# Optimization experiments

Measured on AMD Instinct MI355X. Metric: run time of the kernel, lower is better.

The kernel has to match this reference:

```python
"""One inference step of a 2-layer hybrid causal decoder trunk, for a prompt group and a sample group sharing all weights.

Layer pattern (trunk layer index l, residual stream shared by all sub-layers):
  even l: x += W_o_ab @ concat(A(h), B(h)),  h = RMSNorm(x), one combined projection h @ w_in_ab -> [qA | kA | vA | uB | vB]
          A = sliding-window (128) grouped-query attention, QK-norm, T5 relative-position bias, per-head sinks
          B = chunked (128) gMLP spatial gating: u * (W_s v + b), W_s causal 128x128 per channel group
  odd l:  x += W_o_c @ (RMSNorm_head(HGRN2(q, f, i)) * sigmoid(g)),  one combined projection -> [q | f | i | g]
  every l: x += SwiGLU(RMSNorm(x))

Inputs:
  x_prompt   (BATCH, SEQ, D_MODEL)            positions 0..SEQ-1
  x_sample   (DEC_BATCH, DEC_SEQ, D_MODEL)    positions PAST_LEN..PAST_LEN+DEC_SEQ-1
  cache_k, cache_v (N_AB_LAYERS, DEC_BATCH, min(WINDOW, PAST_LEN), A_KV_HEADS, A_HEAD_DIM)
             last window rows of keys (after QK-norm) / values of mixer A
  state_hgrn (N_C_LAYERS, DEC_BATCH, C_HEADS, C_KEY_DIM, C_VAL_DIM)  HGRN2 matrix state
  followed by the weights.
Output tuple:
  y_prompt          (BATCH, SEQ, D_MODEL)
  y_sample          (DEC_BATCH, DEC_SEQ, D_MODEL)
  new_k_prompt      (N_AB_LAYERS, BATCH, min(WINDOW, SEQ), A_KV_HEADS, A_HEAD_DIM)
  new_v_prompt      (N_AB_LAYERS, BATCH, min(WINDOW, SEQ), A_KV_HEADS, A_HEAD_DIM)
  new_k_sample      (N_AB_LAYERS, DEC_BATCH, min(WINDOW, PAST_LEN), A_KV_HEADS, A_HEAD_DIM)
  new_v_sample      (N_AB_LAYERS, DEC_BATCH, min(WINDOW, PAST_LEN), A_KV_HEADS, A_HEAD_DIM)
  gmlp_v_prompt     (N_AB_LAYERS, BATCH, rows of final chunk (=128), B_WIDTH)
  gmlp_v_sample     (N_AB_LAYERS, DEC_BATCH, DEC_SEQ, B_WIDTH)   v rows of the new chunk
  state_hgrn_prompt (N_C_LAYERS, BATCH, C_HEADS, C_KEY_DIM, C_VAL_DIM)
  state_hgrn_sample (N_C_LAYERS, DEC_BATCH, C_HEADS, C_KEY_DIM, C_VAL_DIM)
"""
import math
import jax, jax.numpy as jnp
from jax import lax

D_MODEL = 1024
BATCH = 4
SEQ = 4096
DEPTH = 2
DEC_BATCH = 128
DEC_SEQ = 1
PAST_LEN = 8192

N_AB_LAYERS = (DEPTH + 1) // 2
N_C_LAYERS = DEPTH // 2
A_HEADS = 8
A_KV_HEADS = 2
A_HEAD_DIM = 64
A_GROUP = A_HEADS // A_KV_HEADS
WINDOW = 128
ATTN_SCALE = A_HEAD_DIM ** -0.5
NUM_BUCKETS = 32
MAX_DISTANCE = 128
A_Q = A_HEADS * A_HEAD_DIM
A_KV = A_KV_HEADS * A_HEAD_DIM
B_GROUPS = 8
B_GROUP_DIM = 64
B_WIDTH = B_GROUPS * B_GROUP_DIM
B_CHUNK = 128
AB_IN = A_Q + 2 * A_KV + 2 * B_WIDTH
AB_MIX = A_Q + B_WIDTH
C_HEADS = 8
C_KEY_DIM = 128
C_VAL_DIM = D_MODEL // C_HEADS
C_F = C_HEADS * C_KEY_DIM
C_V = C_HEADS * C_VAL_DIM
C_IN = 2 * C_F + 2 * C_V
C_CHUNK = 32
D_FF = ((8 * D_MODEL + 767) // 768) * 256
EPS = 1e-6


def _rms(x, g):
    xf = x.astype(jnp.float32)
    y = xf * lax.rsqrt(jnp.mean(xf * xf, axis=-1, keepdims=True) + EPS)
    return (y * g.astype(jnp.float32)).astype(x.dtype)


def _layernorm(x, g, b):
    xf = x.astype(jnp.float32)
    xc = xf - jnp.mean(xf, axis=-1, keepdims=True)
    y = xc * lax.rsqrt(jnp.mean(xc * xc, axis=-1, keepdims=True) + EPS)
    return (y * g.astype(jnp.float32) + b.astype(jnp.float32)).astype(x.dtype)


def _t5_bucket(dist):
    max_exact = NUM_BUCKETS // 2
    d = jnp.maximum(dist, 0)
    dl = jnp.maximum(d, 1).astype(jnp.float32)
    large = max_exact + (jnp.log(dl / max_exact) / math.log(MAX_DISTANCE / max_exact)
                         * (NUM_BUCKETS - max_exact)).astype(jnp.int32)
    large = jnp.minimum(large, NUM_BUCKETS - 1)
    return jnp.where(d < max_exact, d, large)


def _band_bias(dist, ok, rel_bias):
    ok = ok & (dist >= 0) & (dist < WINDOW)
    tab = rel_bias.astype(jnp.float32)[_t5_bucket(dist)]
    tab = jnp.moveaxis(tab, -1, -3)
    b = jnp.where(ok[..., None, :, :], tab, -jnp.inf)
    return b.reshape(b.shape[:-3] + (A_KV_HEADS, A_GROUP) + b.shape[-2:])


def _sink_attend(q, k, v, bias, sink):
    s = jnp.einsum('...qhgd,...khd->...hgqk', q, k, preferred_element_type=jnp.float32) * ATTN_SCALE + bias
    sk = jnp.broadcast_to(sink.astype(jnp.float32).reshape(A_KV_HEADS, A_GROUP, 1, 1), s.shape[:-1] + (1,))
    p = jax.nn.softmax(jnp.concatenate([s, sk], axis=-1), axis=-1)[..., :-1]
    return jnp.einsum('...hgqk,...khd->...qhgd', p.astype(v.dtype), v)


def _ab_project(h, w_in, q_norm, k_norm):
    bn, L = h.shape[:2]
    z = h @ w_in
    q, k, v, zu, zv = jnp.split(z, [A_Q, A_Q + A_KV, A_Q + 2 * A_KV, A_Q + 2 * A_KV + B_WIDTH], axis=-1)
    q = _rms(q.reshape(bn, L, A_HEADS, A_HEAD_DIM), q_norm)
    k = _rms(k.reshape(bn, L, A_KV_HEADS, A_HEAD_DIM), k_norm)
    v = v.reshape(bn, L, A_KV_HEADS, A_HEAD_DIM)
    return q, k, v, zu, zv


def _swa_prompt(q, k, v, rel_bias, sink):
    bn, L = q.shape[:2]
    nb = L // WINDOW
    qb = q.reshape(bn, nb, WINDOW, A_KV_HEADS, A_GROUP, A_HEAD_DIM)

    def band(x):
        xp = jnp.pad(x, ((0, 0), (WINDOW, 0), (0, 0), (0, 0))).reshape(bn, nb + 1, WINDOW, A_KV_HEADS, A_HEAD_DIM)
        return jnp.concatenate([xp[:, :-1], xp[:, 1:]], axis=2)

    qi = jnp.arange(WINDOW)
    kj = jnp.arange(2 * WINDOW)
    dist = qi[:, None] + WINDOW - kj[None, :]
    kpos = jnp.arange(nb)[:, None] * WINDOW - WINDOW + kj[None, :]
    bias = _band_bias(dist, (kpos >= 0)[:, None, :], rel_bias)
    o = _sink_attend(qb, band(k), band(v), bias, sink)
    return o.reshape(bn, L, A_Q)


def _swa_step(q, k_new, v_new, cache_k, cache_v, rel_bias, sink):
    bn, L = q.shape[:2]
    wb = cache_k.shape[1]
    k_all = jnp.concatenate([cache_k.astype(k_new.dtype), k_new], axis=1)
    v_all = jnp.concatenate([cache_v.astype(v_new.dtype), v_new], axis=1)
    qpos = PAST_LEN + jnp.arange(L)
    kpos = PAST_LEN - wb + jnp.arange(wb + L)
    bias = _band_bias(qpos[:, None] - kpos[None, :], (kpos >= 0)[None, :], rel_bias)
    o = _sink_attend(q.reshape(bn, L, A_KV_HEADS, A_GROUP, A_HEAD_DIM), k_all, v_all, bias, sink)
    return o.reshape(bn, L, A_Q), k_all[:, L:], v_all[:, L:]


def _chunk_gmlp(zu, zv, ln_g, ln_b, w_s, b_s):
    bn, L = zu.shape[:2]
    u = jax.nn.gelu(zu, approximate=False)
    v = _layernorm(jax.nn.gelu(zv, approximate=False), ln_g, ln_b)
    nc = -(-L // B_CHUNK)
    pad = nc * B_CHUNK - L
    vp = jnp.pad(v, ((0, 0), (0, pad), (0, 0))).reshape(bn, nc, B_CHUNK, B_GROUPS, B_GROUP_DIM)
    w = jnp.where(jnp.tril(jnp.ones((B_CHUNK, B_CHUNK), bool)), w_s, 0.0).astype(v.dtype)
    s = jnp.einsum('gts,bcsgd->bctgd', w, vp) + b_s.T.astype(v.dtype)[:, :, None]
    s = s.reshape(bn, nc * B_CHUNK, B_WIDTH)[:, :L]
    open_start = ((L - 1) // B_CHUNK) * B_CHUNK
    return u * s, v[:, open_start:]


def _hgrn2_scan(q, fl, i, lb, s0):
    bn, L = q.shape[:2]
    f = lb + (1.0 - lb) * jax.nn.sigmoid(fl.astype(jnp.float32))
    g = jnp.log(f)
    kk = 1.0 - f
    c = min(C_CHUNK, L)
    nc = -(-L // c)
    pad = nc * c - L

    def chunks(x):
        x = jnp.pad(x.astype(jnp.float32), ((0, 0), (0, pad), (0, 0), (0, 0)))
        return x.reshape(bn, nc, c, x.shape[2], x.shape[3]).transpose(1, 0, 3, 2, 4)

    mask = jnp.tril(jnp.ones((c, c), bool))[:, :, None]

    def step(S, xs):
        qc, kc, vc, gc = xs
        b = jnp.cumsum(gc, axis=2)
        o = jnp.einsum('bhtd,bhde->bhte', qc * jnp.exp(b), S)
        decay = jnp.exp(jnp.where(mask, b[:, :, :, None, :] - b[:, :, None, :, :], -jnp.inf))
        att = jnp.einsum('bhtd,bhsd,bhtsd->bhts', qc, kc, decay)
        o = o + jnp.einsum('bhts,bhse->bhte', att, vc)
        b_last = b[:, :, -1:, :]
        S = jnp.exp(b_last[:, :, 0, :])[..., None] * S + jnp.einsum('bhsd,bhse->bhde', kc * jnp.exp(b_last - b), vc)
        return S, o

    S, o = lax.scan(step, s0.astype(jnp.float32), (chunks(q), chunks(kk), chunks(i), chunks(g)))
    o = o.transpose(1, 0, 3, 2, 4).reshape(bn, nc * c, q.shape[2], i.shape[3])[:, :L]
    return o, S


def _hgrn_mixer(h, w_in, lb_l, out_norm, w_out, s0):
    bn, L = h.shape[:2]
    z = h @ w_in
    q, fl, i, gt = jnp.split(z, [C_F, 2 * C_F, 2 * C_F + C_V], axis=-1)
    o, S = _hgrn2_scan(q.reshape(bn, L, C_HEADS, C_KEY_DIM), fl.reshape(bn, L, C_HEADS, C_KEY_DIM),
                       i.reshape(bn, L, C_HEADS, C_VAL_DIM), lb_l.reshape(C_HEADS, C_KEY_DIM), s0)
    o = _rms(o.astype(h.dtype), out_norm) * jax.nn.sigmoid(gt).reshape(bn, L, C_HEADS, C_VAL_DIM)
    return o.reshape(bn, L, C_V) @ w_out, S


def _ffn(x, g, w_gate, w_up, w_down):
    h = _rms(x, g)
    return x + (jax.nn.silu(h @ w_gate) * (h @ w_up)) @ w_down


def setup_inputs(seed: int = 0) -> dict:
    key = jax.random.key(seed)
    ks = jax.random.split(key, 24)

    def nrm(k, shape, scale):
        return scale * jax.random.normal(k, shape, jnp.float32)

    wbuf = min(WINDOW, PAST_LEN)
    return {
        'x_prompt': nrm(ks[0], (BATCH, SEQ, D_MODEL), 1.0),
        'x_sample': nrm(ks[1], (DEC_BATCH, DEC_SEQ, D_MODEL), 1.0),
        'cache_k': nrm(ks[2], (N_AB_LAYERS, DEC_BATCH, wbuf, A_KV_HEADS, A_HEAD_DIM), 1.0),
        'cache_v': nrm(ks[3], (N_AB_LAYERS, DEC_BATCH, wbuf, A_KV_HEADS, A_HEAD_DIM), 1.0),
        'state_hgrn': nrm(ks[4], (N_C_LAYERS, DEC_BATCH, C_HEADS, C_KEY_DIM, C_VAL_DIM), 0.5),
        'norm_mix': 1.0 + nrm(ks[5], (DEPTH, D_MODEL), 0.05),
        'norm_ffn': 1.0 + nrm(ks[6], (DEPTH, D_MODEL), 0.05),
        'w_in_ab': nrm(ks[7], (N_AB_LAYERS, D_MODEL, AB_IN), D_MODEL ** -0.5),
        'w_out_ab': nrm(ks[8], (N_AB_LAYERS, AB_MIX, D_MODEL), AB_MIX ** -0.5),
        'q_norm': 1.0 + nrm(ks[9], (N_AB_LAYERS, A_HEAD_DIM), 0.05),
        'k_norm': 1.0 + nrm(ks[10], (N_AB_LAYERS, A_HEAD_DIM), 0.05),
        'attn_sink': nrm(ks[11], (N_AB_LAYERS, A_HEADS), 0.5),
        'rel_bias': nrm(ks[12], (NUM_BUCKETS, A_HEADS), 0.5),
        'gmlp_ln_g': 1.0 + nrm(ks[13], (N_AB_LAYERS, B_WIDTH), 0.05),
        'gmlp_ln_b': nrm(ks[14], (N_AB_LAYERS, B_WIDTH), 0.02),
        'gmlp_w_s': nrm(ks[15], (N_AB_LAYERS, B_GROUPS, B_CHUNK, B_CHUNK), B_CHUNK ** -0.5),
        'gmlp_b_s': 1.0 + nrm(ks[16], (N_AB_LAYERS, B_GROUPS, B_CHUNK), 0.1),
        'w_in_c': nrm(ks[17], (N_C_LAYERS, D_MODEL, C_IN), D_MODEL ** -0.5),
        'c_lower_bounds': nrm(ks[18], (DEPTH, C_F), 0.1),
        'c_out_norm': 1.0 + nrm(ks[19], (N_C_LAYERS, C_VAL_DIM), 0.05),
        'w_out_c': nrm(ks[20], (N_C_LAYERS, C_V, D_MODEL), C_V ** -0.5),
        'w_gate': nrm(ks[21], (DEPTH, D_MODEL, D_FF), D_MODEL ** -0.5),
        'w_up': nrm(ks[22], (DEPTH, D_MODEL, D_FF), D_MODEL ** -0.5),
        'w_down': nrm(ks[23], (DEPTH, D_FF, D_MODEL), D_FF ** -0.5),
    }


def reference(x_prompt, x_sample, cache_k, cache_v, state_hgrn,
              norm_mix, norm_ffn, w_in_ab, w_out_ab, q_norm, k_norm, attn_sink, rel_bias,
              gmlp_ln_g, gmlp_ln_b, gmlp_w_s, gmlp_b_s,
              w_in_c, c_lower_bounds, c_out_norm, w_out_c,
              w_gate, w_up, w_down):
    lb = jax.nn.softmax(c_lower_bounds.astype(jnp.float32), axis=0)
    lb = jnp.cumsum(lb, axis=0) - lb[0:1]

    xp, xs = x_prompt, x_sample
    kp_l, vp_l, ks_l, vs_l = [], [], [], []
    gvp_l, gvs_l, sp_l, ss_l = [], [], [], []
    for l in range(DEPTH):
        j = l // 2
        hp = _rms(xp, norm_mix[l])
        hs = _rms(xs, norm_mix[l])
        if l % 2 == 0:
            q, k, v, zu, zv = _ab_project(hp, w_in_ab[j], q_norm[j], k_norm[j])
            a = _swa_prompt(q, k, v, rel_bias, attn_sink[j])
            b, gv = _chunk_gmlp(zu, zv, gmlp_ln_g[j], gmlp_ln_b[j], gmlp_w_s[j], gmlp_b_s[j])
            xp = xp + jnp.concatenate([a, b], axis=-1) @ w_out_ab[j]
            nwin = min(WINDOW, k.shape[1])
            kp_l.append(k[:, -nwin:])
            vp_l.append(v[:, -nwin:])
            gvp_l.append(gv)
            q, k, v, zu, zv = _ab_project(hs, w_in_ab[j], q_norm[j], k_norm[j])
            a, kw, vw = _swa_step(q, k, v, cache_k[j], cache_v[j], rel_bias, attn_sink[j])
            b, gv = _chunk_gmlp(zu, zv, gmlp_ln_g[j], gmlp_ln_b[j], gmlp_w_s[j], gmlp_b_s[j])
            xs = xs + jnp.concatenate([a, b], axis=-1) @ w_out_ab[j]
            ks_l.append(kw)
            vs_l.append(vw)
            gvs_l.append(gv)
        else:
            s0 = jnp.zeros((xp.shape[0], C_HEADS, C_KEY_DIM, C_VAL_DIM), jnp.float32)
            o, s = _hgrn_mixer(hp, w_in_c[j], lb[l], c_out_norm[j], w_out_c[j], s0)
            xp = xp + o
            sp_l.append(s.astype(xp.dtype))
            o, s = _hgrn_mixer(hs, w_in_c[j], lb[l], c_out_norm[j], w_out_c[j], state_hgrn[j])
            xs = xs + o
            ss_l.append(s.astype(state_hgrn.dtype))
        xp = _ffn(xp, norm_ffn[l], w_gate[l], w_up[l], w_down[l])
        xs = _ffn(xs, norm_ffn[l], w_gate[l], w_up[l], w_down[l])

    new_k_prompt = jnp.stack(kp_l)
    new_v_prompt = jnp.stack(vp_l)
    new_k_sample = jnp.stack(ks_l)
    new_v_sample = jnp.stack(vs_l)
    gmlp_v_prompt = jnp.stack(gvp_l)
    gmlp_v_sample = jnp.stack(gvs_l)
    state_hgrn_prompt = jnp.stack(sp_l)
    state_hgrn_sample = jnp.stack(ss_l)
    return (xp, xs, new_k_prompt, new_v_prompt, new_k_sample, new_v_sample,
            gmlp_v_prompt, gmlp_v_sample, state_hgrn_prompt, state_hgrn_sample)
```

## Files before the change

### kernel.hip

```cpp
#include <hip/hip_runtime.h>
#include <math.h>
#include <stdint.h>
#include <cstdio>

#define LAS __attribute__((address_space(3)))
typedef unsigned short bf16_t;
typedef short bf16x8 __attribute__((ext_vector_type(8)));
typedef float f32x4 __attribute__((ext_vector_type(4)));
typedef float f32x2 __attribute__((ext_vector_type(2)));
typedef unsigned u32x4 __attribute__((ext_vector_type(4)));
typedef unsigned u32x2 __attribute__((ext_vector_type(2)));

namespace fk {
constexpr int DM = 1024, SEQ = 4096, NBATCH = 4, DEC = 128;
constexpr int MP = NBATCH * SEQ, MTOT = MP + DEC, MPAD = 16640;
constexpr int N_INAB = 1792, FF = 2816, N_GU = 2 * FF, N_INC = 4096;
constexpr float EPS = 1e-6f;
constexpr float LOG2E = 1.4426950408889634f;
#ifndef NSEG_
#define NSEG_ 8
#endif
constexpr int NSEG = NSEG_, SEGLEN = SEQ / NSEG, CH = 32;

constexpr size_t MiB = 1u << 20;
constexpr size_t WS_CTL = 0, CTL_BYTES = MiB;
constexpr size_t SZ_INAB = (size_t)N_INAB * DM * 2, SZ_SQ = (size_t)DM * DM * 2, SZ_GU = (size_t)N_GU * DM * 2, SZ_DN = (size_t)DM * FF * 2, SZ_INC = (size_t)N_INC * DM * 2;
constexpr size_t WS_W_INAB = 1 * MiB, WS_W_OUTAB = WS_W_INAB + SZ_INAB, WS_W_GU0 = WS_W_OUTAB + SZ_SQ, WS_W_DN0 = WS_W_GU0 + SZ_GU;
constexpr size_t WS_W_INC = WS_W_DN0 + SZ_DN, WS_W_OUTC = WS_W_INC + SZ_INC, WS_W_GU1 = WS_W_OUTC + SZ_SQ, WS_W_DN1 = WS_W_GU1 + SZ_GU;
constexpr size_t WS_WTRIL = WS_W_DN1 + SZ_DN;
constexpr size_t WS_SMALL = 50 * MiB;
constexpr size_t WS_SS = WS_SMALL;
constexpr size_t WS_LNS = WS_SS + (size_t)MPAD * 16 * 4;
constexpr size_t WS_BIAS2 = WS_LNS + (size_t)MPAD * 16 * 4;
constexpr size_t WS_LBT = WS_BIAS2 + 8 * 128 * 4;
constexpr size_t WS_ATOT = WS_LBT + 1024 * 4;
constexpr size_t WS_A = 53 * MiB;
constexpr size_t A_BYTES = (size_t)MPAD * DM * 2;
constexpr size_t WS_B = WS_A + A_BYTES;
constexpr size_t WS_END = WS_B + 5 * A_BYTES;
static_assert(WS_WTRIL + 8 * 128 * 128 * 2 <= WS_SMALL && WS_ATOT + 256 * 128 * 4 <= WS_A && WS_END <= 256 * MiB, "ws map");
constexpr size_t WS_SLOC = WS_W_INAB;
static_assert(WS_SLOC + (size_t)256 * 128 * 128 * 4 <= WS_W_INC, "sloc overlay");
constexpr size_t B_Q0 = 0, B_K0 = B_Q0 + (size_t)MPAD * 512 * 2, B_V0 = B_K0 + (size_t)MPAD * 128 * 2, B_U0 = B_V0 + (size_t)MPAD * 128 * 2, B_GV0 = B_U0 + (size_t)MPAD * 512 * 2;
constexpr size_t B_XB = 0, B_HID = A_BYTES;
static_assert(B_GV0 + (size_t)MPAD * 512 * 2 <= 5 * A_BYTES && B_HID + (size_t)MPAD * FF * 2 <= 5 * A_BYTES, "B map");
constexpr int CW_BAR = 4096;

constexpr int RING_BYTES = 131072, MISC_OFF = RING_BYTES + 320, LDS_BYTES = 147456;

typedef __bf16 bf16x2_t __attribute__((ext_vector_type(2)));
__device__ __forceinline__ unsigned cvt_pk_bf16(float lo, float hi) { const f32x2 v = {lo, hi}; const bf16x2_t b = __builtin_convertvector(v, bf16x2_t); return __builtin_bit_cast(unsigned, b); }
__device__ __forceinline__ bf16_t f2bf(float f) { return (bf16_t)(cvt_pk_bf16(f, 0.f) & 0xffffu); }
__device__ __forceinline__ float bf2f(unsigned u) { return __uint_as_float(u << 16); }
__device__ __forceinline__ float bflo(unsigned w) { return __uint_as_float(w << 16); }
__device__ __forceinline__ float bfhi(unsigned w) { return __uint_as_float(w & 0xffff0000u); }
__device__ __forceinline__ unsigned short f2h(float f) { _Float16 h = (_Float16)f; return __builtin_bit_cast(unsigned short, h); }
__device__ __forceinline__ float h2f(unsigned short u) { return (float)__builtin_bit_cast(_Float16, u); }
__device__ __forceinline__ float ex2(float x) { return __builtin_amdgcn_exp2f(x); }
__device__ __forceinline__ float sigm(float x) { return __builtin_amdgcn_rcpf(1.f + ex2(-x * LOG2E)); }
__device__ __forceinline__ float wsum(float v) {
#pragma unroll
    for (int o = 1; o < 64; o <<= 1) v += __shfl_xor(v, o);
    return v;
}
__device__ __forceinline__ float wmax(float v) {
#pragma unroll
    for (int o = 1; o < 64; o <<= 1) v = fmaxf(v, __shfl_xor(v, o));
    return v;
}
__device__ __forceinline__ f32x2 gelu_pk(f32x2 v) {
    const f32x2 av = __builtin_elementwise_abs(v), d = av * 0.2316418882f + 1.0f;
    f32x2 t; t.x = __builtin_amdgcn_rcpf(d.x); t.y = __builtin_amdgcn_rcpf(d.y);
    f32x2 q = t * 0.5307027145f + (-0.7265760135f); q = q * t + 0.7107068705f; q = q * t + (-0.142248368f); q = q * t + 0.127414796f; q = q * t;
    const f32x2 s = (v * v) * (-0.72134752044f);
    f32x2 e; e.x = ex2(s.x); e.y = ex2(s.y);
    const f32x2 m = v * (q * e), r = v - m;
    f32x2 o; o.x = v.x < 0.f ? m.x : r.x; o.y = v.y < 0.f ? m.y : r.y; return o;
}
__device__ __forceinline__ f32x4 gelu4(f32x4 v) { f32x2 a = gelu_pk((f32x2){v[0], v[1]}), b = gelu_pk((f32x2){v[2], v[3]}); return (f32x4){a.x, a.y, b.x, b.y}; }
__device__ __forceinline__ u32x4 pack8(f32x4 a, f32x4 b) { u32x4 w; w.x = cvt_pk_bf16(a[0], a[1]); w.y = cvt_pk_bf16(a[2], a[3]); w.z = cvt_pk_bf16(b[0], b[1]); w.w = cvt_pk_bf16(b[2], b[3]); return w; }
__device__ __forceinline__ u32x2 pack4(f32x4 a) { u32x2 w; w.x = cvt_pk_bf16(a[0], a[1]); w.y = cvt_pk_bf16(a[2], a[3]); return w; }
__device__ __forceinline__ f32x4 mfma16(bf16x8 a, bf16x8 b, f32x4 c) { return __builtin_amdgcn_mfma_f32_16x16x32_bf16(a, b, c, 0, 0, 0); }

__device__ __constant__ int T5B[128] = {0, 1, 2, 3, 4, 5, 6, 7, 8, 9, 10, 11, 12, 13, 14, 15, 16, 16, 16, 17, 17, 18, 18, 18, 19, 19, 19, 20, 20, 20, 20, 21, 21, 21, 21, 22, 22, 22, 22, 22, 23, 23, 23, 23, 23, 23, 24, 24, 24, 24, 24, 24, 25, 25, 25, 25, 25, 25, 25, 26, 26, 26, 26, 26, 26, 26, 26, 27, 27, 27, 27, 27, 27, 27, 27, 27, 27, 28, 28, 28, 28, 28, 28, 28, 28, 28, 28, 29, 29, 29, 29, 29, 29, 29, 29, 29, 29, 29, 29, 30, 30, 30, 30, 30, 30, 30, 30, 30, 30, 30, 30, 30, 30, 31, 31, 31, 31, 31, 31, 31, 31, 31, 31, 31, 31, 31, 31, 31};

#define XB_TMO      128
#define XB_XCNT(j)  (256  + 64 * (j))
#define XB_XSUB(j)  (1280 + 64 * (j))
#define XB_XGEN(j)  (2304 + 64 * (j))
#define XB_TOP      3328
#define XB_TOPGEN   3392
#define XCD_BAR_WORDS 3456
#define XB_SPIN_CAP (1u << 18)
__device__ __forceinline__ unsigned xb_ld(unsigned* p)              { return __hip_atomic_load(p, __ATOMIC_RELAXED, __HIP_MEMORY_SCOPE_AGENT); }
__device__ __forceinline__ unsigned xb_add(unsigned* p, unsigned v) { return __hip_atomic_fetch_add(p, v, __ATOMIC_RELAXED, __HIP_MEMORY_SCOPE_AGENT); }
__device__ __forceinline__ unsigned xb_xcc_id() { return (unsigned)__builtin_amdgcn_s_getreg((3 << 11) | 20) & 0xFu; }
#define XB_SPIN(cond, bar) do { unsigned _sp = 0; while (cond) { __builtin_amdgcn_s_sleep(1); \
    if ((++_sp & 255u) == 0u) { if (xb_ld(&(bar)[XB_TMO])) break; if (_sp > XB_SPIN_CAP) { atomicAdd(&(bar)[XB_TMO], 1u); break; } } } } while (0)
struct XcdBarrier { unsigned* bar; unsigned x; volatile LAS unsigned* st; };
__device__ __forceinline__ XcdBarrier xcd_barrier_post(unsigned* bar, volatile LAS unsigned* st) {
    XcdBarrier b; b.bar = bar; b.x = xb_xcc_id(); b.st = st;
    if (threadIdx.x == 0) (void)xb_add(&bar[XB_XCNT(b.x)], 1u);
    return b;
}
__device__ __forceinline__ void xcd_barrier_complete(unsigned* bar, unsigned x, unsigned& nloc, unsigned& nx) {
    const unsigned G = gridDim.x * gridDim.y * gridDim.z;
    unsigned sum, cnt, mine, sp = 0u;
    for (;;) {
        sum = 0u; cnt = 0u; mine = 0u;
#pragma unroll
        for (unsigned j = 0; j < 16; ++j) { const unsigned c = xb_ld(&bar[XB_XCNT(j)]); sum += c; cnt += (c > 0u) ? 1u : 0u; mine = (j == x) ? c : mine; }
        if (sum == G) break;
        __builtin_amdgcn_s_sleep(1);
        if ((++sp & 255u) == 0u) { if (xb_ld(&bar[XB_TMO])) break; if (sp > XB_SPIN_CAP) { atomicAdd(&bar[XB_TMO], 1u); break; } }
    }
    nloc = mine > 0u ? mine : 1u; nx = cnt > 0u ? cnt : 1u;
}
__device__ __forceinline__ void xcd_barrier(const XcdBarrier& b) {
    asm volatile("s_waitcnt vmcnt(0)" ::: "memory");
    __syncthreads();
    if (threadIdx.x == 0) {
        unsigned* bar = b.bar;
        __builtin_amdgcn_s_waitcnt(0);
        unsigned nloc = b.st[0], nx = b.st[1];
        if (nloc == 0u) { xcd_barrier_complete(bar, b.x, nloc, nx); b.st[0] = nloc; b.st[1] = nx; }
        const unsigned old = xb_add(&bar[XB_XSUB(b.x)], 1u);
        const unsigned gen = old / nloc;
        if (old + 1u == (gen + 1u) * nloc) {
            __builtin_amdgcn_fence(__ATOMIC_RELEASE, "agent");
            asm volatile("s_waitcnt vmcnt(0)" ::: "memory");
            const unsigned og = xb_add(&bar[XB_TOP], 1u);
            const unsigned tg = og / nx;
            if (og + 1u == (tg + 1u) * nx) xb_add(&bar[XB_TOPGEN], 1u);
            else XB_SPIN(xb_ld(&bar[XB_TOPGEN]) == tg, bar);
            __builtin_amdgcn_fence(__ATOMIC_ACQUIRE, "agent");
            xb_add(&bar[XB_XGEN(b.x)], 1u);
            asm volatile("s_waitcnt vmcnt(0)" ::: "memory");
        } else {
            XB_SPIN(xb_ld(&bar[XB_XGEN(b.x)]) == gen, bar);
            __builtin_amdgcn_fence(__ATOMIC_ACQUIRE, "agent");
            asm volatile("s_waitcnt vmcnt(0)" ::: "memory");
        }
    }
    __syncthreads();
}

constexpr int BM = 256, BK = 64, HALF = 128, HTB = HALF * BK * 2, NXCD = 8, WGM = 8;
__host__ __device__ __forceinline__ int lds_byte(int r, int c) { const int st = (r >> 4) * 2 + (c >> 5), rr = r & 15, cc = c & 31, ob = rr * 64 + cc * 2; return st * 1024 + (ob ^ (((ob >> 9) & 1) << 5)); }
__host__ __device__ __forceinline__ void stage_rc(int b, int& R, int& C) { const int st = b / 1024, sb = b % 1024, swz = sb ^ (((sb >> 9) & 1) << 5); R = (st >> 1) * 16 + swz / 64; C = (st & 1) * 32 + (swz % 64) / 2; }
struct Unit { int pm, pn; };
struct Gemm { const bf16_t* A; const bf16_t* Bt; int M, N, K; };
struct StaticOrder {
    int nM, nN, nwg, G, c;
    __device__ void init(int M, int N, int G_, int c_) { nM = M / BM; nN = N / BM; nwg = nM * nN; G = G_; c = c_; }
    __device__ bool next(int i, Unit& u) const {
        const long L = (long)i * G + c; if (L >= nwg) return false;
        int wgid = (int)L; { const int q = nwg / NXCD, r = nwg % NXCD, xcd = wgid % NXCD, off = wgid / NXCD; wgid = (xcd < r ? xcd * (q + 1) : r * (q + 1) + (xcd - r) * q) + off; }
        const int nig = WGM * nN, gid = wgid / nig, fm = gid * WGM, gsz = (nM - fm) < WGM ? (nM - fm) : WGM;
        u.pm = fm + ((wgid % nig) % gsz); u.pn = (wgid % nig) / gsz; return true;
    }
};

template <class Epi, bool ALIGN_EPI>
__device__ __forceinline__ void gemm_phase(LAS unsigned char* lds, const Gemm g, const StaticOrder& S, const Epi& E) {
    const int tid = threadIdx.x, wid = __builtin_amdgcn_readfirstlane(tid >> 6), lane = tid & 63, wr = wid >> 2, wc = wid & 3, fr = lane & 15, fq = lane >> 4;
    const int K = g.K, nt = K / BK;
    unsigned voff[2];
#pragma unroll
    for (int i = 0; i < 2; ++i) { int R, C; stage_rc(tid * 16 + i * 8192, R, C); voff[i] = (unsigned)(R * K + C) * 2u; }
    const size_t kstep = (size_t)(BK * 2);
    const size_t hstep = (size_t)HALF * K * 2;
    const size_t tstep = 2 * hstep;
    const unsigned ldsw = (unsigned)wid * 1024u;
    const int aoff = lds_byte(wr * 64 + fr, fq * 8), boff = lds_byte(wc * 32 + fr, fq * 8);
#define PG8_SA(b, h) (((b) * 2 + (h)) * HTB)
#define PG8_SB(b, h) ((4 + (b) * 2 + (h)) * HTB)
#define PG8_STAGE(bufoff, gbase) do { _Pragma("unroll") for (int _i = 0; _i < 2; ++_i) \
        __builtin_amdgcn_global_load_lds((const unsigned*)((const char*)(gbase) + voff[_i]), (LAS unsigned*)(lds + (bufoff) + ldsw + _i * 8192), 16, 0, 0); } while (0)
#define PG8_LDA(dst, b, h) do { _Pragma("unroll") for (int m = 0; m < 4; ++m) _Pragma("unroll") for (int k = 0; k < 2; ++k) dst[m][k] = *(const LAS bf16x8*)(lds + PG8_SA(b, h) + aoff + m * 2048 + k * 1024); } while (0)
#define PG8_LDB(dst, b, h) do { _Pragma("unroll") for (int n = 0; n < 2; ++n) _Pragma("unroll") for (int k = 0; k < 2; ++k) dst[n][k] = *(const LAS bf16x8*)(lds + PG8_SB(b, h) + boff + n * 2048 + k * 1024); } while (0)
#define PG8_MMA(ai, bj, At, Bt) do { __builtin_amdgcn_s_setprio(1); _Pragma("unroll") for (int m = 0; m < 4; ++m) _Pragma("unroll") for (int n = 0; n < 2; ++n) _Pragma("unroll") for (int k = 0; k < 2; ++k) \
        acc[ai][bj][m][n] = __builtin_amdgcn_mfma_f32_16x16x32_bf16(Bt[n][k], At[m][k], acc[ai][bj][m][n], 0, 0, 0); __builtin_amdgcn_s_setprio(0); } while (0)
#define PG8_WAIT_V(n) asm volatile("s_waitcnt vmcnt(" #n ")" ::: "memory")
#define PG8_WAIT_L(n) asm volatile("s_waitcnt lgkmcnt(" #n ")" ::: "memory")
#define PG8_BAR __builtin_amdgcn_s_barrier()
#define PG8_SCHED __builtin_amdgcn_sched_barrier(0)
    Unit cur, nxt; int ui = 0;
    if (!S.next(0, cur)) return;
    LAS float* rtab = (LAS float*)(lds + RING_BYTES + 1024);
    if constexpr (Epi::USE_RINV) { if (tid < 256) rtab[tid] = E.rinv_row(cur.pm * BM + tid); }
    f32x4 acc[2][2][4][2];
#pragma unroll
    for (int a = 0; a < 2; ++a)
#pragma unroll
        for (int b = 0; b < 2; ++b)
#pragma unroll
            for (int m = 0; m < 4; ++m)
#pragma unroll
                for (int n = 0; n < 2; ++n) acc[a][b][m][n] = (f32x4){0.f, 0.f, 0.f, 0.f};
    bf16x8 At[4][2], B0[2][2], B1[2][2];
    const char* cA = (const char*)g.A + (size_t)cur.pm * tstep; const char* cB = (const char*)g.Bt + (size_t)cur.pn * tstep;
    PG8_STAGE(PG8_SB(0, 0), cB); PG8_STAGE(PG8_SB(0, 1), cB + hstep); PG8_STAGE(PG8_SA(0, 0), cA); PG8_STAGE(PG8_SA(0, 1), cA + hstep);
    if (wr == 1) PG8_BAR;
    PG8_WAIT_V(2); PG8_BAR;
    PG8_STAGE(PG8_SB(1, 0), cB + kstep); PG8_STAGE(PG8_SA(1, 0), cA + kstep); PG8_STAGE(PG8_SB(1, 1), cB + hstep + kstep);
    PG8_WAIT_V(6); PG8_BAR;
    for (;;) {
        const bool has_next = S.next(ui + 1, nxt);
        const char* nA = has_next ? (const char*)g.A + (size_t)nxt.pm * tstep : cA; const char* nB = has_next ? (const char*)g.Bt + (size_t)nxt.pn * tstep : cB;
        for (int t = 0; t < nt; t += 2) {
            const bool last = (t == nt - 2);
            const char* a1 = cA + (size_t)(t + 1) * kstep;
            const char* a2 = last ? nA : cA + (size_t)(t + 2) * kstep; const char* b2 = last ? nB : cB + (size_t)(t + 2) * kstep;
            const char* a3 = a2 + kstep; const char* b3 = b2 + kstep;
            PG8_LDB(B0, 0, 0); PG8_LDB(B1, 0, 1); PG8_SCHED; PG8_LDA(At, 0, 0); PG8_STAGE(PG8_SA(1, 1), a1 + hstep);
            PG8_WAIT_V(8); PG8_WAIT_L(0); PG8_BAR; PG8_MMA(0, 0, At, B0); PG8_MMA(0, 1, At, B1); PG8_BAR; PG8_SCHED;
            PG8_LDA(At, 0, 1); PG8_STAGE(PG8_SB(0, 0), b2); PG8_STAGE(PG8_SB(0, 1), b2 + hstep); PG8_STAGE(PG8_SA(0, 0), a2);
            PG8_WAIT_V(8); PG8_WAIT_L(0); PG8_BAR; PG8_MMA(1, 0, At, B0); PG8_MMA(1, 1, At, B1); PG8_BAR; PG8_SCHED;
            PG8_LDB(B0, 1, 0); PG8_LDB(B1, 1, 1); PG8_SCHED; PG8_LDA(At, 1, 0); PG8_STAGE(PG8_SA(0, 1), a2 + hstep);
            PG8_WAIT_V(8); PG8_WAIT_L(0); PG8_BAR; PG8_MMA(0, 0, At, B0); PG8_MMA(0, 1, At, B1); PG8_BAR; PG8_SCHED;
            PG8_LDA(At, 1, 1); PG8_STAGE(PG8_SB(1, 0), b3); PG8_STAGE(PG8_SB(1, 1), b3 + hstep); PG8_STAGE(PG8_SA(1, 0), a3);
            PG8_WAIT_V(8); PG8_WAIT_L(0); PG8_BAR; PG8_MMA(1, 0, At, B0); PG8_MMA(1, 1, At, B1); PG8_BAR; PG8_SCHED;
        }
        if constexpr (ALIGN_EPI) { if (wr == 0) PG8_BAR; }
        float rnext = 0.f;
        if constexpr (Epi::USE_RINV) { if (has_next && tid < 256) rnext = E.rinv_row(nxt.pm * BM + tid); }
        E(acc, cur, wr, wc, fr, fq, rtab + (ui & 1) * 256);
        if constexpr (Epi::USE_RINV) { if (has_next && tid < 256) rtab[((ui + 1) & 1) * 256 + tid] = rnext; }
        if (!has_next) break;
#pragma unroll
        for (int a = 0; a < 2; ++a)
#pragma unroll
            for (int b = 0; b < 2; ++b)
#pragma unroll
                for (int m = 0; m < 4; ++m)
#pragma unroll
                    for (int n = 0; n < 2; ++n) acc[a][b][m][n] = (f32x4){0.f, 0.f, 0.f, 0.f};
        cur = nxt; cA = nA; cB = nB; ++ui;
        if constexpr (ALIGN_EPI) { if (wr == 1) PG8_BAR; }
    }
    PG8_WAIT_V(0);
    if constexpr (!ALIGN_EPI) { if (wr == 0) PG8_BAR; }
    PG8_BAR;
#undef PG8_SA
#undef PG8_SB
#undef PG8_STAGE
#undef PG8_LDA
#undef PG8_LDB
#undef PG8_MMA
#undef PG8_WAIT_V
#undef PG8_WAIT_L
#undef PG8_BAR
#undef PG8_SCHED
}
}
namespace fk {
struct Args {
    const float* in[24]; float* out; unsigned char* ws_; int ph_lo, ph_hi;
    __device__ __forceinline__ const float* x_prompt() const { return in[0]; }
    __device__ __forceinline__ const float* x_sample() const { return in[1]; }
    __device__ __forceinline__ const float* cache_k() const { return in[2]; }
    __device__ __forceinline__ const float* cache_v() const { return in[3]; }
    __device__ __forceinline__ const float* state_hgrn() const { return in[4]; }
    __device__ __forceinline__ const float* norm_mix() const { return in[5]; }
    __device__ __forceinline__ const float* norm_ffn() const { return in[6]; }
    __device__ __forceinline__ const float* w_in_ab() const { return in[7]; }
    __device__ __forceinline__ const float* w_out_ab() const { return in[8]; }
    __device__ __forceinline__ const float* q_norm() const { return in[9]; }
    __device__ __forceinline__ const float* k_norm() const { return in[10]; }
    __device__ __forceinline__ const float* attn_sink() const { return in[11]; }
    __device__ __forceinline__ const float* rel_bias() const { return in[12]; }
    __device__ __forceinline__ const float* gmlp_ln_g() const { return in[13]; }
    __device__ __forceinline__ const float* gmlp_ln_b() const { return in[14]; }
    __device__ __forceinline__ const float* gmlp_w_s() const { return in[15]; }
    __device__ __forceinline__ const float* gmlp_b_s() const { return in[16]; }
    __device__ __forceinline__ const float* w_in_c() const { return in[17]; }
    __device__ __forceinline__ const float* c_lb() const { return in[18]; }
    __device__ __forceinline__ const float* c_out_norm() const { return in[19]; }
    __device__ __forceinline__ const float* w_out_c() const { return in[20]; }
    __device__ __forceinline__ const float* w_gate() const { return in[21]; }
    __device__ __forceinline__ const float* w_up() const { return in[22]; }
    __device__ __forceinline__ const float* w_down() const { return in[23]; }
    __device__ __forceinline__ unsigned char* ws() const { return ws_; }
    __device__ __forceinline__ float* X() const { return out; }
    __device__ __forceinline__ float* nkp() const { return out + (size_t)MTOT * DM; }
    __device__ __forceinline__ float* nvp() const { return nkp() + 4 * 128 * 128; }
    __device__ __forceinline__ float* nks() const { return nvp() + 4 * 128 * 128; }
    __device__ __forceinline__ float* nvs() const { return nks() + (size_t)128 * 128 * 128; }
    __device__ __forceinline__ float* gvp() const { return nvs() + (size_t)128 * 128 * 128; }
    __device__ __forceinline__ float* gvs() const { return gvp() + 4 * 128 * 512; }
    __device__ __forceinline__ float* stp() const { return gvs() + 128 * 512; }
    __device__ __forceinline__ float* sts() const { return stp() + (size_t)4 * 8 * 16384; }
};

__device__ __forceinline__ int slot_col(int map, int np, int& which) {
    const int pn = np >> 8, s = np & 255, bj = s >> 7, wc = (s >> 5) & 3, n = (s >> 4) & 1, fq = (s >> 2) & 3, e = s & 3;
    which = 0;
    if (map == 0) return 256 * pn + 64 * wc + 32 * bj + 8 * fq + 4 * n + e;
    if (map == 1) return 256 * pn + 128 * bj + 32 * wc + 8 * fq + 4 * n + e;
    which = n; return 128 * pn + 32 * wc + 8 * fq + 4 * bj + e;
}
__device__ __forceinline__ void wconv_item(LAS unsigned char* lds, const float* w_s0, const float* w_s1, const int w_srcN, const float* w_gs, bf16_t* w_dst, const int w_K, const int w_map, const int w_nnt, int item) {
    const int tid = threadIdx.x, lane = tid & 63, wv = tid >> 6;
    const int nt = item % w_nnt, kt = item / w_nnt, n0 = nt * 64, k0 = kt * 64;
    LAS bf16_t* T = (LAS bf16_t*)lds;
    int which; const int col = slot_col(w_map, n0 + lane, which);
    const float* src = which ? w_s1 : w_s0;
#pragma unroll
    for (int j = 0; j < 8; ++j) {
        const int k = k0 + wv * 8 + j;
        float v = src[(size_t)k * w_srcN + col];
        if (w_gs) v *= w_gs[k];
        T[lane * 66 + wv * 8 + j] = f2bf(v);
    }
    __syncthreads();
    {
        const int row = tid >> 3, ch = tid & 7;
        const LAS unsigned* p = (const LAS unsigned*)(T + row * 66 + ch * 8);
        u32x4 o; o.x = p[0]; o.y = p[1]; o.z = p[2]; o.w = p[3];
        *(u32x4*)(w_dst + (size_t)(n0 + row) * w_K + k0 + ch * 8) = o;
    }
    __syncthreads();
}
__device__ __forceinline__ void p0_prologue(const Args& P, LAS unsigned char* lds) {
    const int tid = threadIdx.x, lane = tid & 63, wv = tid >> 6, blk = blockIdx.x, G = gridDim.x;
    unsigned char* ws = P.ws();
#ifndef P0_DUP
#define P0_DUP 0
#endif
    for (int dupw_ = 0; dupw_ < ((P0_DUP & 1) ? 2 : 1); ++dupw_) {
    int base = 0;
#define WCONV(S0, S1, SRCN, GS, DST, KK, NSL, MAP) do { const int nit_ = ((NSL) / 64) * ((KK) / 64); \
        for (int i_ = (blk - base % G + G) % G; i_ < nit_; i_ += G) wconv_item(lds, S0, S1, SRCN, GS, (bf16_t*)(ws + (DST)), KK, MAP, (NSL) / 64, i_); base += nit_; } while (0)
    WCONV(P.w_in_ab(), nullptr, N_INAB, P.norm_mix(), WS_W_INAB, DM, N_INAB, 0);
    WCONV(P.w_out_ab(), nullptr, DM, nullptr, WS_W_OUTAB, DM, DM, 1);
    WCONV(P.w_gate(), P.w_up(), FF, P.norm_ffn(), WS_W_GU0, DM, N_GU, 2);
    WCONV(P.w_down(), nullptr, DM, nullptr, WS_W_DN0, FF, DM, 1);
    WCONV(P.w_in_c(), nullptr, N_INC, P.norm_mix() + DM, WS_W_INC, DM, N_INC, 1);
    WCONV(P.w_out_c(), nullptr, DM, nullptr, WS_W_OUTC, DM, DM, 1);
    WCONV(P.w_gate() + (size_t)DM * FF, P.w_up() + (size_t)DM * FF, FF, P.norm_ffn() + DM, WS_W_GU1, DM, N_GU, 2);
    WCONV(P.w_down() + (size_t)FF * DM, nullptr, DM, nullptr, WS_W_DN1, FF, DM, 1);
#undef WCONV
    }
    bf16_t* XB = (bf16_t*)(ws + WS_A);
    float* SS = (float*)(ws + WS_SS);
    for (int dupx_ = 0; dupx_ < ((P0_DUP & 2) ? 2 : 1); ++dupx_)
    for (int row = blk * 8 + wv; row < MTOT; row += G * 8) {
        const float* xr = (row < MP) ? P.x_prompt() + (size_t)row * DM : P.x_sample() + (size_t)(row - MP) * DM;
        float s = 0.f;
#pragma unroll
        for (int j = 0; j < 4; ++j) {
            const f32x4 v = *(const f32x4*)(xr + 4 * lane + 256 * j);
            s += (v[0] * v[0] + v[1] * v[1]) + (v[2] * v[2] + v[3] * v[3]);
            *(u32x2*)(XB + (size_t)row * DM + 4 * lane + 256 * j) = pack4(v);
        }
        s = wsum(s);
        if (lane < 16) SS[(size_t)row * 16 + lane] = (lane == 0) ? s : 0.f;
    }
    if (blk == 0) {
        float* B2 = (float*)(ws + WS_BIAS2);
        for (int i = tid; i < 8 * 128; i += 512) { const int h = i >> 7, d = i & 127; B2[i] = P.rel_bias()[T5B[d] * 8 + h] * LOG2E; }
        float* LBT = (float*)(ws + WS_LBT);
        for (int i = tid; i < 1024; i += 512) { const float c0 = P.c_lb()[i], c1 = P.c_lb()[1024 + i]; LBT[i] = 1.f / (1.f + expf(c0 - c1)); }
    }
    if (blk >= 1 && blk < 9) {
        const int g = blk - 1; bf16_t* WT = (bf16_t*)(ws + WS_WTRIL) + (size_t)g * 128 * 128; const float* wsrc = P.gmlp_w_s() + (size_t)g * 128 * 128;
        for (int i = tid; i < 128 * 128; i += 512) { const int t = i >> 7, s = i & 127; WT[i] = (s <= t) ? f2bf(wsrc[i]) : (bf16_t)0; }
    }
}

__device__ __forceinline__ float row_rinv(const float* SS, int row) {
    const f32x4* p = (const f32x4*)(SS + (size_t)row * 16);
    const f32x4 a = p[0], b = p[1], c = p[2], d = p[3];
    const float s = ((a[0] + a[1]) + (a[2] + a[3])) + ((b[0] + b[1]) + (b[2] + b[3])) + ((c[0] + c[1]) + (c[2] + c[3])) + ((d[0] + d[1]) + (d[2] + d[3]));
    return rsqrtf(s * (1.f / DM) + EPS);
}
__device__ __forceinline__ float sum4(f32x4 v) { return (v[0] + v[1]) + (v[2] + v[3]); }
__device__ __forceinline__ float sumsq4(f32x4 v) { return (v[0] * v[0] + v[1] * v[1]) + (v[2] * v[2] + v[3] * v[3]); }

struct EpiInAb {
    static constexpr bool USE_RINV = true;
    __device__ __forceinline__ float rinv_row(int row) const { return row_rinv(SS, row); }
    const float* SS; bf16_t *Q, *K, *V, *U, *GV; float* LNS; const float *qn, *kn; float *nkp, *nvp, *nks, *nvs;
    __device__ __forceinline__ void operator()(const f32x4 (&acc)[2][2][4][2], const Unit& u, int wr, int wc, int fr, int fq, const LAS float* rt) const {
        const int pn = u.pn;
#pragma unroll
        for (int ai = 0; ai < 2; ++ai)
#pragma unroll
            for (int m = 0; m < 4; ++m) {
                const int row = u.pm * BM + ai * HALF + wr * 64 + m * 16 + fr;
                if (row >= MTOT) continue;
                const float rinv = rt[ai * HALF + wr * 64 + m * 16 + fr];
                f32x4 v[2][2];
#pragma unroll
                for (int bj = 0; bj < 2; ++bj)
#pragma unroll
                    for (int n = 0; n < 2; ++n) v[bj][n] = acc[ai][bj][m][n] * rinv;
                const int d0 = 8 * fq;
                if (pn < 2 || (pn == 2 && wc < 2)) {
                    float ss = (sumsq4(v[0][0]) + sumsq4(v[0][1])) + (sumsq4(v[1][0]) + sumsq4(v[1][1]));
                    ss += __shfl_xor(ss, 16); ss += __shfl_xor(ss, 32);
                    const float r = rsqrtf(ss * (1.f / 64.f) + EPS);
                    const bool isq = pn < 2;
                    const float* nw = isq ? qn : kn;
                    const float sc = isq ? r * (0.125f * LOG2E) : r;
                    bf16_t* dst = isq ? Q + (size_t)row * 512 + (4 * pn + wc) * 64 : K + (size_t)row * 128 + wc * 64;
                    float* fo = nullptr;
                    if (!isq) {
                        if ((u.pm & 15) == 15 && ai == 1) { const int b = u.pm >> 4, i = row - (b * SEQ + SEQ - 128); fo = nkp + ((size_t)(b * 128 + i) * 2 + wc) * 64; }
                        if (u.pm == 64) { const int b = row - MP; fo = nks + ((size_t)(b * 128 + 127) * 2 + wc) * 64; }
                    }
#pragma unroll
                    for (int bj = 0; bj < 2; ++bj) {
                        const f32x4 w0 = *(const f32x4*)(nw + 32 * bj + d0), w1 = *(const f32x4*)(nw + 32 * bj + d0 + 4);
                        const f32x4 o0 = v[bj][0] * w0 * sc, o1 = v[bj][1] * w1 * sc;
                        *(u32x4*)(dst + 32 * bj + d0) = pack8(o0, o1);
                        if (fo) { *(f32x4*)(fo + 32 * bj + d0) = o0; *(f32x4*)(fo + 32 * bj + d0 + 4) = o1; }
                    }
                } else if (pn == 2) {
                    const int kvh = wc - 2;
                    bf16_t* dst = V + (size_t)row * 128 + kvh * 64;
                    float* fo = nullptr;
                    if ((u.pm & 15) == 15 && ai == 1) { const int b = u.pm >> 4, i = row - (b * SEQ + SEQ - 128); fo = nvp + ((size_t)(b * 128 + i) * 2 + kvh) * 64; }
                    if (u.pm == 64) { const int b = row - MP; fo = nvs + ((size_t)(b * 128 + 127) * 2 + kvh) * 64; }
#pragma unroll
                    for (int bj = 0; bj < 2; ++bj) {
                        *(u32x4*)(dst + 32 * bj + d0) = pack8(v[bj][0], v[bj][1]);
                        if (fo) { *(f32x4*)(fo + 32 * bj + d0) = v[bj][0]; *(f32x4*)(fo + 32 * bj + d0 + 4) = v[bj][1]; }
                    }
                } else if (pn < 5) {
                    bf16_t* dst = U + (size_t)row * 512 + (pn - 3) * 256 + wc * 64;
#pragma unroll
                    for (int bj = 0; bj < 2; ++bj) *(u32x4*)(dst + 32 * bj + d0) = pack8(gelu4(v[bj][0]), gelu4(v[bj][1]));
                } else {
                    bf16_t* dst = GV + (size_t)row * 512 + (pn - 5) * 256 + wc * 64;
                    float s1 = 0.f, s2 = 0.f;
#pragma unroll
                    for (int bj = 0; bj < 2; ++bj) {
                        const f32x4 g0 = gelu4(v[bj][0]), g1 = gelu4(v[bj][1]);
                        s1 += sum4(g0) + sum4(g1); s2 += sumsq4(g0) + sumsq4(g1);
                        *(u32x4*)(dst + 32 * bj + d0) = pack8(g0, g1);
                    }
                    s1 += __shfl_xor(s1, 16); s1 += __shfl_xor(s1, 32);
                    s2 += __shfl_xor(s2, 16); s2 += __shfl_xor(s2, 32);
                    if (fq == 0) *(f32x2*)(LNS + (size_t)row * 16 + ((pn - 5) * 4 + wc) * 2) = (f32x2){s1, s2};
                }
            }
    }
};

template <int MODE> struct EpiRes {
    static constexpr bool USE_RINV = false;
    __device__ __forceinline__ float rinv_row(int) const { return 0.f; }
    const float* xin_p; const float* xin_s; const bf16_t* RB_;
    bf16_t* OB; float* OF; float* SS;
    __device__ __forceinline__ void operator()(const f32x4 (&acc)[2][2][4][2], const Unit& u, int wr, int wc, int fr, int fq, const LAS float* rt) const {
#pragma unroll
        for (int ai = 0; ai < 2; ++ai) {
            f32x4 pre[4][2][2];
#pragma unroll
            for (int m = 0; m < 4; ++m) {
                const int row = u.pm * BM + ai * HALF + wr * 64 + m * 16 + fr;
                const int rr = row < MTOT ? row : 0;
#pragma unroll
                for (int bj = 0; bj < 2; ++bj) {
                    const int c0 = u.pn * BM + bj * HALF + wc * 32 + 8 * fq;
                    if (MODE == 0) {
                        const float* src = (rr < MP) ? xin_p + (size_t)rr * DM : xin_s + (size_t)(rr - MP) * DM;
                        pre[m][bj][0] = *(const f32x4*)(src + c0); pre[m][bj][1] = *(const f32x4*)(src + c0 + 4);
                    } else {
                        const u32x4 w = *(const u32x4*)(RB_ + (size_t)rr * DM + c0);
                        pre[m][bj][0] = (f32x4){bflo(w.x), bfhi(w.x), bflo(w.y), bfhi(w.y)}; pre[m][bj][1] = (f32x4){bflo(w.z), bfhi(w.z), bflo(w.w), bfhi(w.w)};
                    }
                }
            }
            asm volatile("" ::: "memory");
#pragma unroll
            for (int m = 0; m < 4; ++m) {
                const int row = u.pm * BM + ai * HALF + wr * 64 + m * 16 + fr;
                if (row >= MTOT) continue;
                float ss = 0.f;
#pragma unroll
                for (int bj = 0; bj < 2; ++bj) {
                    const int c0 = u.pn * BM + bj * HALF + wc * 32 + 8 * fq;
                    const f32x4 o0 = pre[m][bj][0] + acc[ai][bj][m][0], o1 = pre[m][bj][1] + acc[ai][bj][m][1];
                    if (MODE == 2) { *(f32x4*)(OF + (size_t)row * DM + c0) = o0; *(f32x4*)(OF + (size_t)row * DM + c0 + 4) = o1; }
                    else { *(u32x4*)(OB + (size_t)row * DM + c0) = pack8(o0, o1); ss += sumsq4(o0) + sumsq4(o1); }
                }
                if (MODE != 2) {
                    ss += __shfl_xor(ss, 16); ss += __shfl_xor(ss, 32);
                    if (fq == 0) SS[(size_t)row * 16 + u.pn * 4 + wc] = ss;
                }
            }
            asm volatile("" ::: "memory");
        }
    }
};

struct EpiGU {
    static constexpr bool USE_RINV = true;
    __device__ __forceinline__ float rinv_row(int row) const { return row_rinv(SS, row); }
    const float* SS; bf16_t* HID;
    __device__ __forceinline__ void operator()(const f32x4 (&acc)[2][2][4][2], const Unit& u, int wr, int wc, int fr, int fq, const LAS float* rt) const {
#pragma unroll
        for (int ai = 0; ai < 2; ++ai)
#pragma unroll
            for (int m = 0; m < 4; ++m) {
                const int row = u.pm * BM + ai * HALF + wr * 64 + m * 16 + fr;
                if (row >= MTOT) continue;
                const float rinv = rt[ai * HALF + wr * 64 + m * 16 + fr];
                f32x4 h[2];
#pragma unroll
                for (int bj = 0; bj < 2; ++bj) {
                    const f32x4 g = acc[ai][bj][m][0] * rinv, up = acc[ai][bj][m][1] * rinv;
#pragma unroll
                    for (int e = 0; e < 4; ++e) h[bj][e] = g[e] * sigm(g[e]) * up[e];
                }
                *(u32x4*)(HID + (size_t)row * FF + u.pn * 128 + wc * 32 + 8 * fq) = pack8(h[0], h[1]);
            }
    }
};

struct EpiInC {
    static constexpr bool USE_RINV = true;
    __device__ __forceinline__ float rinv_row(int row) const { return row_rinv(SS, row); }
    const float* SS; const float* LBT; bf16_t *Q1, *K1, *I1, *SG1; unsigned short* LF;
    __device__ __forceinline__ void operator()(const f32x4 (&acc)[2][2][4][2], const Unit& u, int wr, int wc, int fr, int fq, const LAS float* rt) const {
        const int type = u.pn >> 2, cb = (u.pn & 3) * 256;
#pragma unroll
        for (int ai = 0; ai < 2; ++ai)
#pragma unroll
            for (int m = 0; m < 4; ++m) {
                const int row = u.pm * BM + ai * HALF + wr * 64 + m * 16 + fr;
                if (row >= MTOT) continue;
                const float rinv = rt[ai * HALF + wr * 64 + m * 16 + fr];
#pragma unroll
                for (int bj = 0; bj < 2; ++bj) {
                    const int c0 = cb + bj * HALF + wc * 32 + 8 * fq;
                    const f32x4 v0 = acc[ai][bj][m][0] * rinv, v1 = acc[ai][bj][m][1] * rinv;
                    const size_t off = (size_t)row * DM + c0;
                    if (type == 0) *(u32x4*)(Q1 + off) = pack8(v0, v1);
                    else if (type == 2) *(u32x4*)(I1 + off) = pack8(v0, v1);
                    else if (type == 3) {
                        f32x4 s0, s1;
#pragma unroll
                        for (int e = 0; e < 4; ++e) { s0[e] = sigm(v0[e]); s1[e] = sigm(v1[e]); }
                        *(u32x4*)(SG1 + off) = pack8(s0, s1);
                    } else {
                        const f32x4 l0 = *(const f32x4*)(LBT + c0), l1 = *(const f32x4*)(LBT + c0 + 4);
                        f32x4 k0, k1; u32x4 lw;
                        float lf[8];
#pragma unroll
                        for (int e = 0; e < 4; ++e) {
                            const float f0 = l0[e] + (1.f - l0[e]) * sigm(v0[e]), f1 = l1[e] + (1.f - l1[e]) * sigm(v1[e]);
                            k0[e] = 1.f - f0; k1[e] = 1.f - f1; lf[e] = f0; lf[4 + e] = f1;
                        }
                        lw.x = (unsigned)f2h(lf[0]) | ((unsigned)f2h(lf[1]) << 16); lw.y = (unsigned)f2h(lf[2]) | ((unsigned)f2h(lf[3]) << 16);
                        lw.z = (unsigned)f2h(lf[4]) | ((unsigned)f2h(lf[5]) << 16); lw.w = (unsigned)f2h(lf[6]) | ((unsigned)f2h(lf[7]) << 16);
                        *(u32x4*)(K1 + off) = pack8(k0, k1);
                        *(u32x4*)(LF + off) = lw;
                    }
                }
            }
    }
};
}
namespace fk {
__device__ __forceinline__ void attn_prompt_unit(const Args& P, LAS unsigned char* lds, int b, int qb, int kvh) {
    const int tid = threadIdx.x, lane = tid & 63, w = __builtin_amdgcn_readfirstlane(tid >> 6), li = lane & 15, gq = lane >> 4;
    unsigned char* ws = P.ws();
    const bf16_t* Q = (const bf16_t*)(ws + WS_B + B_Q0); const bf16_t* K = (const bf16_t*)(ws + WS_B + B_K0); const bf16_t* V = (const bf16_t*)(ws + WS_B + B_V0);
    bf16_t* MIX = (bf16_t*)(ws + WS_A);
    LAS bf16_t* KS = (LAS bf16_t*)lds;
    LAS bf16_t* VT = (LAS bf16_t*)(lds + 36864);
    LAS float* B2 = (LAS float*)(lds + 36864 + 33280);
    LAS float* SK = B2 + 512;
    const int rowbase = b * SEQ + qb * 128 - 128;
#pragma unroll
    for (int i = 0; i < 4; ++i) {
        const int p = tid + 512 * i, j = p >> 3, ch = p & 7;
        u32x4 kv4 = (u32x4){0u, 0u, 0u, 0u}, vv4 = (u32x4){0u, 0u, 0u, 0u};
        if (qb > 0 || j >= 128) {
            kv4 = *(const u32x4*)(K + (size_t)(rowbase + j) * 128 + kvh * 64 + ch * 8);
            vv4 = *(const u32x4*)(V + (size_t)(rowbase + j) * 128 + kvh * 64 + ch * 8);
        }
        *(LAS u32x4*)(KS + j * 72 + ch * 8) = kv4;
        LAS bf16_t* vt = VT + (ch * 8) * 260 + j;
        vt[0 * 260] = (bf16_t)(vv4.x & 0xffffu); vt[1 * 260] = (bf16_t)(vv4.x >> 16);
        vt[2 * 260] = (bf16_t)(vv4.y & 0xffffu); vt[3 * 260] = (bf16_t)(vv4.y >> 16);
        vt[4 * 260] = (bf16_t)(vv4.z & 0xffffu); vt[5 * 260] = (bf16_t)(vv4.z >> 16);
        vt[6 * 260] = (bf16_t)(vv4.w & 0xffffu); vt[7 * 260] = (bf16_t)(vv4.w >> 16);
    }
    { const float* B2g = (const float*)(ws + WS_BIAS2); B2[tid] = B2g[(4 * kvh + (tid >> 7)) * 128 + (tid & 127)]; if (tid < 4) SK[tid] = P.attn_sink()[4 * kvh + tid] * LOG2E; }
    __syncthreads();
    const int g = w >> 1, h = 4 * kvh + g;
    const float sk2 = SK[g];
    for (int a4 = 0; a4 < 4; ++a4) {
        const int a = 4 * (w & 1) + a4;
        const size_t qrow = (size_t)b * SEQ + qb * 128 + 16 * a + li;
        bf16x8 qf[2];
#pragma unroll
        for (int ks = 0; ks < 2; ++ks) qf[ks] = *(const bf16x8*)(Q + qrow * 512 + h * 64 + 32 * ks + 8 * gq);
        const int sb0 = 2 * (a >> 1);
        f32x4 st[10];
#pragma unroll
        for (int i = 0; i < 10; ++i) {
            st[i] = (f32x4){0.f, 0.f, 0.f, 0.f};
#pragma unroll
            for (int ks = 0; ks < 2; ++ks) {
                const bf16x8 kf = *(const LAS bf16x8*)(KS + (16 * (sb0 + i) + li) * 72 + 32 * ks + 8 * gq);
                st[i] = mfma16(kf, qf[ks], st[i]);
            }
        }
        const int iq = 16 * a + li;
        float mx = -INFINITY;
#pragma unroll
        for (int i = 0; i < 10; ++i)
#pragma unroll
            for (int r = 0; r < 4; ++r) {
                const int s = 16 * (sb0 + i) + 4 * gq + r, dist = iq + 128 - s;
                const bool valid = ((unsigned)dist < 128u) && (qb > 0 || s >= 128);
                const float val = valid ? st[i][r] + B2[g * 128 + (dist & 127)] : -INFINITY;
                st[i][r] = val; mx = fmaxf(mx, val);
            }
        mx = fmaxf(mx, __shfl_xor(mx, 16)); mx = fmaxf(mx, __shfl_xor(mx, 32)); mx = fmaxf(mx, sk2);
        float l = 0.f;
#pragma unroll
        for (int i = 0; i < 10; ++i)
#pragma unroll
            for (int r = 0; r < 4; ++r) { const float p = ex2(st[i][r] - mx); st[i][r] = p; l += p; }
        l += __shfl_xor(l, 16); l += __shfl_xor(l, 32); l += ex2(sk2 - mx);
        f32x4 ot[4];
#pragma unroll
        for (int db = 0; db < 4; ++db) ot[db] = (f32x4){0.f, 0.f, 0.f, 0.f};
#pragma unroll
        for (int t = 0; t < 5; ++t) {
            const u32x4 pw = pack8(st[2 * t], st[2 * t + 1]);
            const bf16x8 pf = __builtin_bit_cast(bf16x8, pw);
#pragma unroll
            for (int db = 0; db < 4; ++db) {
                const LAS bf16_t* vp = VT + (16 * db + li) * 260 + 16 * (sb0 + 2 * t) + 4 * gq;
                const u32x2 lo = *(const LAS u32x2*)vp, hi = *(const LAS u32x2*)(vp + 16);
                const u32x4 vw = (u32x4){lo.x, lo.y, hi.x, hi.y};
                ot[db] = mfma16(__builtin_bit_cast(bf16x8, vw), pf, ot[db]);
            }
        }
        const float inv = 1.f / l;
#pragma unroll
        for (int db = 0; db < 4; ++db) *(u32x2*)(MIX + qrow * DM + h * 64 + 16 * db + 4 * gq) = pack4(ot[db] * inv);
    }
    __syncthreads();
}

__device__ __forceinline__ void gmlp_unit(const Args& P, LAS unsigned char* lds, int b, int chunk, int ghalf) {
    const int tid = threadIdx.x, lane = tid & 63, w = __builtin_amdgcn_readfirstlane(tid >> 6), li = lane & 15, gq = lane >> 4;
    unsigned char* ws = P.ws();
    const bf16_t* U = (const bf16_t*)(ws + WS_B + B_U0); const bf16_t* GV = (const bf16_t*)(ws + WS_B + B_GV0);
    const float* LNS = (const float*)(ws + WS_LNS); const bf16_t* WT = (const bf16_t*)(ws + WS_WTRIL);
    bf16_t* MIX = (bf16_t*)(ws + WS_A);
    LAS float* STAT = (LAS float*)lds;
    const int gi = w >> 1, grp = 4 * ghalf + gi;
    LAS bf16_t* VTg = (LAS bf16_t*)(lds + 1024 + gi * 17408);
    const int r0 = b * SEQ + chunk * 128;
    if (tid < 128) {
        const float* p = LNS + (size_t)(r0 + tid) * 16;
        float s1 = 0.f, s2 = 0.f;
#pragma unroll
        for (int q = 0; q < 8; ++q) { s1 += p[2 * q]; s2 += p[2 * q + 1]; }
        const float mean = s1 * (1.f / 512.f), var = fmaxf(s2 * (1.f / 512.f) - mean * mean, 0.f);
        STAT[2 * tid] = mean; STAT[2 * tid + 1] = rsqrtf(var + EPS);
    }
    __syncthreads();
    const bool lastc = (chunk == SEQ / 128 - 1);
#pragma unroll 2
    for (int i = 0; i < 8; ++i) {
        const int p = (w & 1) * 512 + lane + 64 * i, s = p >> 3, ch = p & 7;
        const u32x4 gw = *(const u32x4*)(GV + (size_t)(r0 + s) * 512 + grp * 64 + ch * 8);
        const float mean = STAT[2 * s], rstd = STAT[2 * s + 1];
        const f32x4 g0 = *(const f32x4*)(P.gmlp_ln_g() + grp * 64 + ch * 8), g1 = *(const f32x4*)(P.gmlp_ln_g() + grp * 64 + ch * 8 + 4);
        const f32x4 b0 = *(const f32x4*)(P.gmlp_ln_b() + grp * 64 + ch * 8), b1 = *(const f32x4*)(P.gmlp_ln_b() + grp * 64 + ch * 8 + 4);
        f32x4 v0, v1;
        v0[0] = (bflo(gw.x) - mean) * rstd * g0[0] + b0[0]; v0[1] = (bfhi(gw.x) - mean) * rstd * g0[1] + b0[1];
        v0[2] = (bflo(gw.y) - mean) * rstd * g0[2] + b0[2]; v0[3] = (bfhi(gw.y) - mean) * rstd * g0[3] + b0[3];
        v1[0] = (bflo(gw.z) - mean) * rstd * g1[0] + b1[0]; v1[1] = (bfhi(gw.z) - mean) * rstd * g1[1] + b1[1];
        v1[2] = (bflo(gw.w) - mean) * rstd * g1[2] + b1[2]; v1[3] = (bfhi(gw.w) - mean) * rstd * g1[3] + b1[3];
        LAS bf16_t* vt = VTg + (ch * 8) * 136 + s;
#pragma unroll
        for (int e = 0; e < 4; ++e) { vt[e * 136] = f2bf(v0[e]); vt[(4 + e) * 136] = f2bf(v1[e]); }
        if (lastc) { float* o = P.gvp() + ((size_t)(b * 128 + s) * 512) + grp * 64 + ch * 8; *(f32x4*)o = v0; *(f32x4*)(o + 4) = v1; }
    }
    __syncthreads();
    for (int tb = 0; tb < 8; ++tb) {
        const int nks = (tb >> 1) + 1;
        f32x4 acc[2] = {(f32x4){0.f, 0.f, 0.f, 0.f}, (f32x4){0.f, 0.f, 0.f, 0.f}};
        for (int ks = 0; ks < nks; ++ks) {
            const bf16x8 wf = *(const bf16x8*)(WT + ((size_t)grp * 128 + 16 * tb + li) * 128 + 32 * ks + 8 * gq);
#pragma unroll
            for (int ci = 0; ci < 2; ++ci) {
                const int cbk = 2 * (w & 1) + ci;
                const bf16x8 vf = *(const LAS bf16x8*)(VTg + (16 * cbk + li) * 136 + 32 * ks + 8 * gq);
                acc[ci] = mfma16(vf, wf, acc[ci]);
            }
        }
        const int t = 16 * tb + li;
        const float bias = P.gmlp_b_s()[grp * 128 + t];
#pragma unroll
        for (int ci = 0; ci < 2; ++ci) {
            const int cbk = 2 * (w & 1) + ci, c = grp * 64 + 16 * cbk + 4 * gq;
            const u32x2 uw = *(const u32x2*)(U + (size_t)(r0 + t) * 512 + c);
            f32x4 o; o[0] = bflo(uw.x) * (acc[ci][0] + bias); o[1] = bfhi(uw.x) * (acc[ci][1] + bias); o[2] = bflo(uw.y) * (acc[ci][2] + bias); o[3] = bfhi(uw.y) * (acc[ci][3] + bias);
            *(u32x2*)(MIX + (size_t)(r0 + t) * DM + 512 + c) = pack4(o);
        }
    }
    __syncthreads();
}

__device__ __forceinline__ void attn_sample_wave(const Args& P, LAS float* scr  , int b, int kvh) {
    const int lane = threadIdx.x & 63;
    unsigned char* ws = P.ws();
    const bf16_t* Q = (const bf16_t*)(ws + WS_B + B_Q0); bf16_t* MIX = (bf16_t*)(ws + WS_A); const float* B2g = (const float*)(ws + WS_BIAS2);
    LAS float* qs = scr; LAS float* ps = scr + 256;
    const size_t row = (size_t)MP + b;
#pragma unroll
    for (int hh = 0; hh < 4; ++hh) qs[hh * 64 + lane] = bf2f(Q[row * 512 + (4 * kvh + hh) * 64 + lane]);
    float sc[2][4];
#pragma unroll
    for (int i = 0; i < 2; ++i) {
        const int a = lane + 64 * i;
        const float* kp = (a < 127) ? P.cache_k() + ((size_t)(b * 128 + a + 1) * 2 + kvh) * 64 : P.nks() + ((size_t)(b * 128 + 127) * 2 + kvh) * 64;
        float* ko = P.nks() + ((size_t)(b * 128 + (a < 127 ? a : 127)) * 2 + kvh) * 64;
        float d0 = 0.f, d1 = 0.f, d2 = 0.f, d3 = 0.f;
#pragma unroll 4
        for (int c = 0; c < 16; ++c) {
            const f32x4 k4 = *(const f32x4*)(kp + 4 * c);
            if (a < 127) *(f32x4*)(ko + 4 * c) = k4;
            const f32x4 q0 = *(const LAS f32x4*)(qs + 4 * c), q1 = *(const LAS f32x4*)(qs + 64 + 4 * c), q2 = *(const LAS f32x4*)(qs + 128 + 4 * c), q3 = *(const LAS f32x4*)(qs + 192 + 4 * c);
            d0 += (q0[0] * k4[0] + q0[1] * k4[1]) + (q0[2] * k4[2] + q0[3] * k4[3]);
            d1 += (q1[0] * k4[0] + q1[1] * k4[1]) + (q1[2] * k4[2] + q1[3] * k4[3]);
            d2 += (q2[0] * k4[0] + q2[1] * k4[1]) + (q2[2] * k4[2] + q2[3] * k4[3]);
            d3 += (q3[0] * k4[0] + q3[1] * k4[1]) + (q3[2] * k4[2] + q3[3] * k4[3]);
        }
        const float* bb = B2g + (4 * kvh) * 128 + (127 - a);
        sc[i][0] = d0 + bb[0]; sc[i][1] = d1 + bb[128]; sc[i][2] = d2 + bb[256]; sc[i][3] = d3 + bb[384];
        asm volatile("" ::: "memory");
    }
    float linv[4];
#pragma unroll
    for (int hh = 0; hh < 4; ++hh) {
        const float sk2 = P.attn_sink()[4 * kvh + hh] * LOG2E;
        const float mx = fmaxf(wmax(fmaxf(sc[0][hh], sc[1][hh])), sk2);
        const float p0 = ex2(sc[0][hh] - mx), p1 = ex2(sc[1][hh] - mx);
        const float l = wsum(p0 + p1) + ex2(sk2 - mx);
        linv[hh] = 1.f / l;
        ps[hh * 128 + lane] = p0; ps[hh * 128 + 64 + lane] = p1;
    }
    float o[4] = {0.f, 0.f, 0.f, 0.f};
#pragma unroll 8
    for (int a = 0; a < 128; ++a) {
        const float vv = (a < 127) ? P.cache_v()[((size_t)(b * 128 + a + 1) * 2 + kvh) * 64 + lane] : P.nvs()[((size_t)(b * 128 + 127) * 2 + kvh) * 64 + lane];
        if (a < 127) P.nvs()[((size_t)(b * 128 + a) * 2 + kvh) * 64 + lane] = vv;
#pragma unroll
        for (int hh = 0; hh < 4; ++hh) o[hh] += ps[hh * 128 + a] * vv;
    }
#pragma unroll
    for (int hh = 0; hh < 4; ++hh) MIX[row * DM + (4 * kvh + hh) * 64 + lane] = f2bf(o[hh] * linv[hh]);
}
__device__ __forceinline__ void attn_sample_block(const Args& P, LAS unsigned char* lds, int b, int kvh) {
    const int tid = threadIdx.x, lane = tid & 63, w = __builtin_amdgcn_readfirstlane(tid >> 6);
    unsigned char* ws = P.ws();
    const bf16_t* Q = (const bf16_t*)(ws + WS_B + B_Q0); bf16_t* MIX = (bf16_t*)(ws + WS_A); const float* B2g = (const float*)(ws + WS_BIAS2);
    LAS float* qs = (LAS float*)lds;
    LAS float* SC = qs + 256;
    LAS float* OP = SC + 512;
    const size_t row = (size_t)MP + b;
    if (tid < 256) qs[tid] = bf2f(Q[row * 512 + (4 * kvh + (tid >> 6)) * 64 + (tid & 63)]);
    __syncthreads();
    {
        const int a = 16 * w + (lane >> 2), qd = lane & 3;
        const float* kp = ((a < 127) ? P.cache_k() + ((size_t)(b * 128 + a + 1) * 2 + kvh) * 64 : P.nks() + ((size_t)(b * 128 + 127) * 2 + kvh) * 64) + 16 * qd;
        f32x4 k4[4];
#pragma unroll
        for (int c = 0; c < 4; ++c) k4[c] = *(const f32x4*)(kp + 4 * c);
        if (a < 127) { float* ko = P.nks() + ((size_t)(b * 128 + a) * 2 + kvh) * 64 + 16 * qd;
#pragma unroll
            for (int c = 0; c < 4; ++c) *(f32x4*)(ko + 4 * c) = k4[c]; }
        float dsum[4];
#pragma unroll
        for (int hh = 0; hh < 4; ++hh) {
            float dd = 0.f;
#pragma unroll
            for (int c = 0; c < 4; ++c) { const f32x4 q4 = *(const LAS f32x4*)(qs + hh * 64 + 16 * qd + 4 * c); dd += (q4[0] * k4[c][0] + q4[1] * k4[c][1]) + (q4[2] * k4[c][2] + q4[3] * k4[c][3]); }
            dd += __shfl_xor(dd, 1); dd += __shfl_xor(dd, 2);
            dsum[hh] = dd;
        }
        if (qd == 0) {
#pragma unroll
            for (int hh = 0; hh < 4; ++hh) SC[hh * 128 + a] = dsum[hh] + B2g[(4 * kvh + hh) * 128 + (127 - a)];
        }
    }
    __syncthreads();
    if (w < 4) {
        const float sk2 = P.attn_sink()[4 * kvh + w] * LOG2E;
        const float s0 = SC[w * 128 + lane], s1 = SC[w * 128 + 64 + lane];
        const float mx = fmaxf(wmax(fmaxf(s0, s1)), sk2);
        const float p0 = ex2(s0 - mx), p1 = ex2(s1 - mx);
        const float inv = 1.f / (wsum(p0 + p1) + ex2(sk2 - mx));
        SC[w * 128 + lane] = p0 * inv; SC[w * 128 + 64 + lane] = p1 * inv;
    }
    __syncthreads();
    {
        float o[4] = {0.f, 0.f, 0.f, 0.f};
        float vv[16];
#pragma unroll
        for (int i = 0; i < 16; ++i) {
            const int a = 16 * w + i;
            vv[i] = (a < 127) ? P.cache_v()[((size_t)(b * 128 + a + 1) * 2 + kvh) * 64 + lane] : P.nvs()[((size_t)(b * 128 + 127) * 2 + kvh) * 64 + lane];
        }
#pragma unroll
        for (int i = 0; i < 16; ++i) {
            const int a = 16 * w + i;
            if (a < 127) P.nvs()[((size_t)(b * 128 + a) * 2 + kvh) * 64 + lane] = vv[i];
#pragma unroll
            for (int hh = 0; hh < 4; ++hh) o[hh] += SC[hh * 128 + a] * vv[i];
        }
#pragma unroll
        for (int hh = 0; hh < 4; ++hh) OP[(w * 4 + hh) * 64 + lane] = o[hh];
    }
    __syncthreads();
    if (tid < 256) {
        float o = 0.f;
#pragma unroll
        for (int ww = 0; ww < 8; ++ww) o += OP[(ww * 4 + (tid >> 6)) * 64 + (tid & 63)];
        MIX[row * DM + (4 * kvh + (tid >> 6)) * 64 + (tid & 63)] = f2bf(o);
    }
    __syncthreads();
}
__device__ __forceinline__ void gmlp_sample_wave(const Args& P, int b) {
    const int lane = threadIdx.x & 63;
    unsigned char* ws = P.ws();
    const bf16_t* U = (const bf16_t*)(ws + WS_B + B_U0); const bf16_t* GV = (const bf16_t*)(ws + WS_B + B_GV0);
    const float* LNS = (const float*)(ws + WS_LNS); bf16_t* MIX = (bf16_t*)(ws + WS_A);
    const size_t row = (size_t)MP + b;
    float s1 = 0.f, s2 = 0.f;
#pragma unroll
    for (int q = 0; q < 8; ++q) { s1 += LNS[row * 16 + 2 * q]; s2 += LNS[row * 16 + 2 * q + 1]; }
    const float mean = s1 * (1.f / 512.f), rstd = rsqrtf(fmaxf(s2 * (1.f / 512.f) - mean * mean, 0.f) + EPS);
    const int c = lane * 8, grp = c >> 6;
    const u32x4 gw = *(const u32x4*)(GV + row * 512 + c), uw = *(const u32x4*)(U + row * 512 + c);
    const float g8[8] = {bflo(gw.x), bfhi(gw.x), bflo(gw.y), bfhi(gw.y), bflo(gw.z), bfhi(gw.z), bflo(gw.w), bfhi(gw.w)};
    const float u8[8] = {bflo(uw.x), bfhi(uw.x), bflo(uw.y), bfhi(uw.y), bflo(uw.z), bfhi(uw.z), bflo(uw.w), bfhi(uw.w)};
    const float w00 = P.gmlp_w_s()[(size_t)grp * 128 * 128], bs0 = P.gmlp_b_s()[grp * 128];
    f32x4 v0, v1, o0, o1;
#pragma unroll
    for (int e = 0; e < 4; ++e) {
        v0[e] = (g8[e] - mean) * rstd * P.gmlp_ln_g()[c + e] + P.gmlp_ln_b()[c + e];
        v1[e] = (g8[4 + e] - mean) * rstd * P.gmlp_ln_g()[c + 4 + e] + P.gmlp_ln_b()[c + 4 + e];
        o0[e] = u8[e] * (w00 * v0[e] + bs0); o1[e] = u8[4 + e] * (w00 * v1[e] + bs0);
    }
    *(f32x4*)(P.gvs() + (size_t)b * 512 + c) = v0; *(f32x4*)(P.gvs() + (size_t)b * 512 + c + 4) = v1;
    *(u32x4*)(MIX + row * DM + 512 + c) = pack8(o0, o1);
}

__device__ __forceinline__ void hgrn_scan_a(const Args& P, LAS unsigned char* lds, int b, int h, int seg) {
    const int tid = threadIdx.x, lane = tid & 63, w = __builtin_amdgcn_readfirstlane(tid >> 6), li = lane & 15, gq = lane >> 4;
    unsigned char* ws = P.ws();
    const bf16_t* K1 = (const bf16_t*)(ws + WS_B + A_BYTES); const bf16_t* I1 = (const bf16_t*)(ws + WS_B + 2 * A_BYTES); const unsigned short* F1 = (const unsigned short*)(ws + WS_B + 4 * A_BYTES);
    float* SLOC = (float*)(ws + WS_SLOC); float* ATOT = (float*)(ws + WS_ATOT);
    LAS bf16_t* KHT = (LAS bf16_t*)lds; LAS bf16_t* VT = (LAS bf16_t*)(lds + 34816); LAS float* TOT = (LAS float*)(lds + 69632);
    const int dp = lane, rg = w;
    const int unit = (b * 8 + h) * NSEG + seg;
    const size_t rowseg = (size_t)b * SEQ + (size_t)seg * SEGLEN;
    const size_t col2 = (size_t)h * 128 + 2 * dp;
    f32x4 Sacc[8];
#pragma unroll
    for (int db = 0; db < 8; ++db) Sacc[db] = (f32x4){0.f, 0.f, 0.f, 0.f};
    float C0 = 1.f, C1 = 1.f;
    constexpr int NSB = SEGLEN / 128;
    unsigned fr[16], kr[16], ir[16];
#pragma unroll
    for (int j = 0; j < 16; ++j) { const size_t off = (rowseg + (size_t)(NSB - 1) * 128 + 16 * rg + j) * DM + col2; fr[j] = *(const unsigned*)(F1 + off); kr[j] = *(const unsigned*)(K1 + off); ir[j] = *(const unsigned*)(I1 + off); }
    for (int sb = NSB - 1; sb >= 0; --sb) {
        float e0[16], e1[16]; unsigned kk[16], vv[16];
        { float p0 = 1.f, p1 = 1.f;
#pragma unroll
          for (int j = 15; j >= 0; --j) { e0[j] = p0; e1[j] = p1; p0 *= h2f((unsigned short)(fr[j] & 0xffffu)); p1 *= h2f((unsigned short)(fr[j] >> 16)); kk[j] = kr[j]; vv[j] = ir[j]; }
          *(LAS f32x2*)(TOT + rg * 128 + 2 * dp) = (f32x2){p0, p1}; }
        { const int nsb = sb > 0 ? sb - 1 : sb;
#pragma unroll
          for (int j = 0; j < 16; ++j) { const size_t off = (rowseg + (size_t)nsb * 128 + 16 * rg + j) * DM + col2; fr[j] = *(const unsigned*)(F1 + off); kr[j] = *(const unsigned*)(K1 + off); ir[j] = *(const unsigned*)(I1 + off); } }
        __syncthreads();
        float g0 = C0, g1 = C1, t0 = 1.f, t1 = 1.f;
#pragma unroll
        for (int r2 = 0; r2 < 8; ++r2) { const f32x2 tt = *(const LAS f32x2*)(TOT + r2 * 128 + 2 * dp); t0 *= tt.x; t1 *= tt.y; if (r2 > rg) { g0 *= tt.x; g1 *= tt.y; } }
        {
            unsigned k0w[8], k1w[8], v0w[8], v1w[8];
#pragma unroll
            for (int jj = 0; jj < 8; ++jj) {
                const int ja = 2 * jj, jb = 2 * jj + 1;
                k0w[jj] = cvt_pk_bf16(bflo(kk[ja]) * (e0[ja] * g0), bflo(kk[jb]) * (e0[jb] * g0));
                k1w[jj] = cvt_pk_bf16(bfhi(kk[ja]) * (e1[ja] * g1), bfhi(kk[jb]) * (e1[jb] * g1));
                v0w[jj] = (vv[ja] & 0xffffu) | (vv[jb] << 16);
                v1w[jj] = (vv[ja] >> 16) | (vv[jb] & 0xffff0000u);
            }
            LAS u32x4* kp0 = (LAS u32x4*)(KHT + (2 * dp) * 136 + 16 * rg); LAS u32x4* kp1 = (LAS u32x4*)(KHT + (2 * dp + 1) * 136 + 16 * rg);
            LAS u32x4* vp0 = (LAS u32x4*)(VT + (2 * dp) * 136 + 16 * rg); LAS u32x4* vp1 = (LAS u32x4*)(VT + (2 * dp + 1) * 136 + 16 * rg);
            kp0[0] = (u32x4){k0w[0], k0w[1], k0w[2], k0w[3]}; kp0[1] = (u32x4){k0w[4], k0w[5], k0w[6], k0w[7]};
            kp1[0] = (u32x4){k1w[0], k1w[1], k1w[2], k1w[3]}; kp1[1] = (u32x4){k1w[4], k1w[5], k1w[6], k1w[7]};
            vp0[0] = (u32x4){v0w[0], v0w[1], v0w[2], v0w[3]}; vp0[1] = (u32x4){v0w[4], v0w[5], v0w[6], v0w[7]};
            vp1[0] = (u32x4){v1w[0], v1w[1], v1w[2], v1w[3]}; vp1[1] = (u32x4){v1w[4], v1w[5], v1w[6], v1w[7]};
        }
        C0 *= t0; C1 *= t1;
        __syncthreads();
#pragma unroll
        for (int ks = 0; ks < 4; ++ks) {
            const bf16x8 bb = *(const LAS bf16x8*)(VT + (16 * w + li) * 136 + 32 * ks + 8 * gq);
#pragma unroll
            for (int db = 0; db < 8; ++db) {
                const bf16x8 a = *(const LAS bf16x8*)(KHT + (16 * db + li) * 136 + 32 * ks + 8 * gq);
                Sacc[db] = mfma16(a, bb, Sacc[db]);
            }
        }
        __syncthreads();
    }
    float* sl = SLOC + (size_t)unit * 16384;
#pragma unroll
    for (int db = 0; db < 8; ++db)
#pragma unroll
        for (int r = 0; r < 4; ++r) sl[((w * 8 + db) * 4 + r) * 64 + lane] = Sacc[db][r];
    if (rg == 0) *(f32x2*)(ATOT + (size_t)unit * 128 + 2 * dp) = (f32x2){C0, C1};
}

template <int MODE = 0>
__device__ __forceinline__ void hgrn_scan_b(const Args& P, LAS unsigned char* lds, int b, int h, int seg) {
    const int tid = threadIdx.x, lane = tid & 63, w = __builtin_amdgcn_readfirstlane(tid >> 6), li = lane & 15, gq = lane >> 4;
    unsigned char* ws = P.ws();
    const bf16_t* Q1 = (const bf16_t*)(ws + WS_B); const bf16_t* K1 = (const bf16_t*)(ws + WS_B + A_BYTES); const bf16_t* I1 = (const bf16_t*)(ws + WS_B + 2 * A_BYTES);
    const bf16_t* SG1 = (const bf16_t*)(ws + WS_B + 3 * A_BYTES); const unsigned short* F1 = (const unsigned short*)(ws + WS_B + 4 * A_BYTES);
    bf16_t* MIX = (bf16_t*)(ws + WS_A);
    const float* SLOC = (const float*)(ws + WS_SLOC); const float* ATOT = (const float*)(ws + WS_ATOT);
    LAS bf16_t* QT = (LAS bf16_t*)lds; LAS bf16_t* KT = (LAS bf16_t*)(lds + 8704); LAS bf16_t* KHT = (LAS bf16_t*)(lds + 17408); LAS bf16_t* VT = (LAS bf16_t*)(lds + 27648);
    LAS bf16_t* ATT = (LAS bf16_t*)(lds + 37888); LAS bf16_t* ST = (LAS bf16_t*)(lds + 40448);
    LAS float* AC = (LAS float*)(lds + 75264); LAS float* TOT = (LAS float*)(lds + 75776); LAS float* OT = (LAS float*)(lds + 79872);
    const int dp = lane, rg = w;
    f32x4 Sacc[8];
#pragma unroll
    for (int db = 0; db < 8; ++db) Sacc[db] = (f32x4){0.f, 0.f, 0.f, 0.f};
    for (int i = 0; i < (MODE == 1 ? 0 : seg); ++i) {
        const int ui = (b * 8 + h) * NSEG + i;
        const float* sl = SLOC + (size_t)ui * 16384; const float* at = ATOT + (size_t)ui * 128;
#pragma unroll
        for (int db = 0; db < 8; ++db) {
            const f32x4 a4 = *(const f32x4*)(at + 16 * db + 4 * gq);
#pragma unroll
            for (int r = 0; r < 4; ++r) Sacc[db][r] = Sacc[db][r] * a4[r] + sl[((w * 8 + db) * 4 + r) * 64 + lane];
        }
    }
#pragma unroll
    for (int db = 0; db < 8; ++db) *(LAS u32x2*)(ST + (16 * w + li) * 136 + 16 * db + 4 * gq) = pack4(Sacc[db]);
    const size_t rowseg = (size_t)b * SEQ + (size_t)seg * SEGLEN;
    const size_t col2 = (size_t)h * 128 + 2 * dp;
    constexpr int NCH = (MODE == 2) ? 1 : SEGLEN / CH;
    const int ot = tid >> 4, oe = (tid & 15) * 8;
    const f32x4 wn0 = *(const f32x4*)(P.c_out_norm() + oe), wn1 = *(const f32x4*)(P.c_out_norm() + oe + 4);
    unsigned fr[4], kr[4], qr[4], ir[4]; u32x4 sgr;
#pragma unroll
    for (int j = 0; j < 4; ++j) { const size_t off = (rowseg + 4 * rg + j) * DM + col2; fr[j] = *(const unsigned*)(F1 + off); kr[j] = *(const unsigned*)(K1 + off); ir[j] = *(const unsigned*)(I1 + off); qr[j] = *(const unsigned*)(Q1 + off); }
    sgr = *(const u32x4*)(SG1 + (rowseg + ot) * DM + h * 128 + oe);
    for (int c = 0; c < NCH; ++c) {
        const size_t row0 = rowseg + (size_t)c * CH;
        float a0[4], a1[4]; unsigned kk[4], qq[4], vv[4];
        { float p0 = 1.f, p1 = 1.f;
#pragma unroll
          for (int j = 0; j < 4; ++j) { p0 *= h2f((unsigned short)(fr[j] & 0xffffu)); p1 *= h2f((unsigned short)(fr[j] >> 16)); a0[j] = p0; a1[j] = p1; kk[j] = kr[j]; qq[j] = qr[j]; vv[j] = ir[j]; }
          *(LAS f32x2*)(TOT + rg * 128 + 2 * dp) = (f32x2){p0, p1}; }
        const u32x4 sgc = sgr;
        { const size_t nrow = row0 + ((c + 1 < NCH) ? CH : 0);
#pragma unroll
          for (int j = 0; j < 4; ++j) { const size_t off = (nrow + 4 * rg + j) * DM + col2; fr[j] = *(const unsigned*)(F1 + off); kr[j] = *(const unsigned*)(K1 + off); ir[j] = *(const unsigned*)(I1 + off); qr[j] = *(const unsigned*)(Q1 + off); }
          sgr = *(const u32x4*)(SG1 + (nrow + ot) * DM + h * 128 + oe); }
        __syncthreads();
        float g0 = 1.f, g1 = 1.f, t0 = 1.f, t1 = 1.f;
#pragma unroll
        for (int r2 = 0; r2 < 8; ++r2) { const f32x2 tt = *(const LAS f32x2*)(TOT + r2 * 128 + 2 * dp); t0 *= tt.x; t1 *= tt.y; if (r2 < rg) { g0 *= tt.x; g1 *= tt.y; } }
        {
            unsigned kh0[2], kh1[2], v0w[2], v1w[2];
            float kh0f[4], kh1f[4];
#pragma unroll
            for (int j = 0; j < 4; ++j) {
                const float A0 = a0[j] * g0, A1 = a1[j] * g1, r0 = __builtin_amdgcn_rcpf(A0), r1 = __builtin_amdgcn_rcpf(A1);
                const float kt0 = bflo(kk[j]) * r0, kt1 = bfhi(kk[j]) * r1;
                const int t = 4 * rg + j;
                *(LAS unsigned*)(QT + t * 136 + 2 * dp) = cvt_pk_bf16(bflo(qq[j]) * A0, bfhi(qq[j]) * A1);
                *(LAS unsigned*)(KT + t * 136 + 2 * dp) = cvt_pk_bf16(kt0, kt1);
                kh0f[j] = kt0 * t0; kh1f[j] = kt1 * t1;
            }
            kh0[0] = cvt_pk_bf16(kh0f[0], kh0f[1]); kh0[1] = cvt_pk_bf16(kh0f[2], kh0f[3]);
            kh1[0] = cvt_pk_bf16(kh1f[0], kh1f[1]); kh1[1] = cvt_pk_bf16(kh1f[2], kh1f[3]);
            v0w[0] = (vv[0] & 0xffffu) | (vv[1] << 16); v0w[1] = (vv[2] & 0xffffu) | (vv[3] << 16);
            v1w[0] = (vv[0] >> 16) | (vv[1] & 0xffff0000u); v1w[1] = (vv[2] >> 16) | (vv[3] & 0xffff0000u);
            *(LAS u32x2*)(KHT + (2 * dp) * 40 + 4 * rg) = (u32x2){kh0[0], kh0[1]}; *(LAS u32x2*)(KHT + (2 * dp + 1) * 40 + 4 * rg) = (u32x2){kh1[0], kh1[1]};
            *(LAS u32x2*)(VT + (2 * dp) * 40 + 4 * rg) = (u32x2){v0w[0], v0w[1]}; *(LAS u32x2*)(VT + (2 * dp + 1) * 40 + 4 * rg) = (u32x2){v1w[0], v1w[1]};
            if (rg == 0) *(LAS f32x2*)(AC + 2 * dp) = (f32x2){t0, t1};
        }
        __syncthreads();
        f32x4 O[2];
#pragma unroll
        for (int tb = 0; tb < 2; ++tb) {
            O[tb] = (f32x4){0.f, 0.f, 0.f, 0.f};
#pragma unroll
            for (int ks = 0; ks < 4; ++ks) {
                const bf16x8 a = *(const LAS bf16x8*)(QT + (16 * tb + li) * 136 + 32 * ks + 8 * gq);
                const bf16x8 bb = *(const LAS bf16x8*)(ST + (16 * w + li) * 136 + 32 * ks + 8 * gq);
                O[tb] = mfma16(a, bb, O[tb]);
            }
        }
        if (w < 4) {
            const int tb = w >> 1, sb = w & 1;
            f32x4 at = (f32x4){0.f, 0.f, 0.f, 0.f};
            if (!(tb == 0 && sb == 1)) {
#pragma unroll
                for (int ks = 0; ks < 4; ++ks) {
                    const bf16x8 a = *(const LAS bf16x8*)(QT + (16 * tb + li) * 136 + 32 * ks + 8 * gq);
                    const bf16x8 bb = *(const LAS bf16x8*)(KT + (16 * sb + li) * 136 + 32 * ks + 8 * gq);
                    at = mfma16(a, bb, at);
                }
            }
#pragma unroll
            for (int r = 0; r < 4; ++r) {
                const int t = 16 * tb + 4 * gq + r, s = 16 * sb + li;
                ATT[t * 40 + s] = (s <= t) ? f2bf(at[r]) : (bf16_t)0;
            }
        }
#pragma unroll
        for (int db = 0; db < 8; ++db) {
            const bf16x8 a = *(const LAS bf16x8*)(KHT + (16 * db + li) * 40 + 8 * gq);
            const bf16x8 bb = *(const LAS bf16x8*)(VT + (16 * w + li) * 40 + 8 * gq);
            const f32x4 a4 = *(const LAS f32x4*)(AC + 16 * db + 4 * gq);
            Sacc[db] = mfma16(a, bb, Sacc[db] * a4);
            *(LAS u32x2*)(ST + (16 * w + li) * 136 + 16 * db + 4 * gq) = pack4(Sacc[db]);
        }
        __syncthreads();
#pragma unroll
        for (int tb = 0; tb < 2; ++tb) {
            const bf16x8 a = *(const LAS bf16x8*)(ATT + (16 * tb + li) * 40 + 8 * gq);
            const bf16x8 bb = *(const LAS bf16x8*)(VT + (16 * w + li) * 40 + 8 * gq);
            O[tb] = mfma16(a, bb, O[tb]);
#pragma unroll
            for (int r = 0; r < 4; ++r) OT[(16 * tb + 4 * gq + r) * 132 + 16 * w + li] = O[tb][r];
        }
        __syncthreads();
        {
            const f32x4 o0 = *(const LAS f32x4*)(OT + ot * 132 + oe), o1 = *(const LAS f32x4*)(OT + ot * 132 + oe + 4);
            float ss = sumsq4(o0) + sumsq4(o1);
            ss += __shfl_xor(ss, 1); ss += __shfl_xor(ss, 2); ss += __shfl_xor(ss, 4); ss += __shfl_xor(ss, 8);
            const float rinv = rsqrtf(ss * (1.f / 128.f) + EPS);
            const f32x4 s0 = (f32x4){bflo(sgc.x), bfhi(sgc.x), bflo(sgc.y), bfhi(sgc.y)}, s1 = (f32x4){bflo(sgc.z), bfhi(sgc.z), bflo(sgc.w), bfhi(sgc.w)};
            *(u32x4*)(MIX + (row0 + ot) * DM + h * 128 + oe) = pack8(o0 * wn0 * s0 * rinv, o1 * wn1 * s1 * rinv);
        }
    }
    if (seg == NSEG - 1) {
        float* so = P.stp() + (size_t)(b * 8 + h) * 16384;
#pragma unroll
        for (int db = 0; db < 8; ++db)
#pragma unroll
            for (int r = 0; r < 4; ++r) so[(size_t)(16 * db + 4 * gq + r) * 128 + 16 * w + li] = Sacc[db][r];
    }
    __syncthreads();
}

__device__ __forceinline__ void hgrn_sample_unit(const Args& P, LAS unsigned char* lds, int b, int h) {
    const int tid = threadIdx.x, lane = tid & 63;
    unsigned char* ws = P.ws();
    const bf16_t* Q1 = (const bf16_t*)(ws + WS_B); const bf16_t* K1 = (const bf16_t*)(ws + WS_B + A_BYTES); const bf16_t* I1 = (const bf16_t*)(ws + WS_B + 2 * A_BYTES);
    const bf16_t* SG1 = (const bf16_t*)(ws + WS_B + 3 * A_BYTES); const unsigned short* LF = (const unsigned short*)(ws + WS_B + 4 * A_BYTES);
    bf16_t* MIX = (bf16_t*)(ws + WS_A);
    LAS float* fv = (LAS float*)(lds + 81920); LAS float* kv = fv + 128; LAS float* qv = kv + 128; LAS float* iv = qv + 128; LAS float* OP = iv + 128; LAS float* RS = OP + 2048;
    const size_t row = (size_t)MP + b;
    if (tid < 128) {
        const size_t off = row * DM + h * 128 + tid;
        fv[tid] = h2f(LF[off]); kv[tid] = bf2f(K1[off]); qv[tid] = bf2f(Q1[off]); iv[tid] = bf2f(I1[off]);
    }
    __syncthreads();
    const int e4 = tid & 31, dg = tid >> 5;
    const float* s0 = P.state_hgrn() + (size_t)(b * 8 + h) * 16384; float* so = P.sts() + (size_t)(b * 8 + h) * 16384;
    const f32x4 i4 = *(const LAS f32x4*)(iv + 4 * e4);
    f32x4 o4 = (f32x4){0.f, 0.f, 0.f, 0.f};
#pragma unroll
    for (int dd = 0; dd < 8; ++dd) {
        const int dq = 8 * dg + dd;
        const f32x4 sv = *(const f32x4*)(s0 + (size_t)dq * 128 + 4 * e4);
        const f32x4 sn = sv * fv[dq] + i4 * kv[dq];
        *(f32x4*)(so + (size_t)dq * 128 + 4 * e4) = sn;
        o4 += sn * qv[dq];
    }
    *(LAS f32x4*)(OP + dg * 128 + 4 * e4) = o4;
    __syncthreads();
    float o = 0.f;
    if (tid < 128) {
#pragma unroll
        for (int g = 0; g < 16; ++g) o += OP[g * 128 + tid];
        const float s = wsum(o * o);
        if (lane == 0) RS[tid >> 6] = s;
    }
    __syncthreads();
    if (tid < 128) {
        const float rinv = rsqrtf((RS[0] + RS[1]) * (1.f / 128.f) + EPS);
        const size_t off = row * DM + h * 128 + tid;
        MIX[off] = f2bf(o * rinv * P.c_out_norm()[tid] * bf2f(SG1[off]));
    }
    __syncthreads();
}


template <int K>
__device__ __forceinline__ void thin_unit(LAS unsigned char* lds, const bf16_t* A  , const bf16_t* Bt, int rg, int cg, f32x4 (&out)[4]) {
    const int tid = threadIdx.x, lane = tid & 63, w = __builtin_amdgcn_readfirstlane(tid >> 6), li = lane & 15, gq = lane >> 4;
    constexpr int KW = K / 8, NKS = KW / 32;
    const bf16_t* ap = A + (size_t)(16 * rg + li) * K + w * KW + 8 * gq;
    const bf16_t* bp = Bt + (size_t)(64 * cg + li) * K + w * KW + 8 * gq;
    f32x4 acc[4];
#pragma unroll
    for (int nb = 0; nb < 4; ++nb) acc[nb] = (f32x4){0.f, 0.f, 0.f, 0.f};
#pragma unroll
    for (int ks = 0; ks < NKS; ++ks) {
        const bf16x8 af = *(const bf16x8*)(ap + 32 * ks);
#pragma unroll
        for (int nb = 0; nb < 4; ++nb) {
            const bf16x8 bf = *(const bf16x8*)(bp + (size_t)(16 * nb) * K + 32 * ks);
            acc[nb] = mfma16(bf, af, acc[nb]);
        }
    }
    LAS f32x4* PART = (LAS f32x4*)lds;
#pragma unroll
    for (int nb = 0; nb < 4; ++nb) PART[(w * 4 + nb) * 64 + lane] = acc[nb];
    __syncthreads();
    if (w == 0) {
#pragma unroll
        for (int nb = 0; nb < 4; ++nb) {
            f32x4 s = PART[nb * 64 + lane];
#pragma unroll
            for (int p = 1; p < 8; ++p) s += PART[(p * 4 + nb) * 64 + lane];
            out[nb] = s;
        }
    }
    __syncthreads();
}
template <int MODE>
__device__ __forceinline__ void thin_epi_res(const f32x4 (&o)[4], int rg, int cg, const float* xin_s, const bf16_t* RB_, bf16_t* OB, float* OF, float* SS) {
    const int lane = threadIdx.x & 63, li = lane & 15, gq = lane >> 4;
    const int row = MP + 16 * rg + li;
    float ss = 0.f;
#pragma unroll
    for (int h = 0; h < 2; ++h) {
        const int c0 = 64 * cg + 32 * h + 8 * gq;
        f32x4 p0, p1;
        if (MODE == 0) { const float* sp = xin_s + (size_t)(16 * rg + li) * DM + c0; p0 = *(const f32x4*)sp; p1 = *(const f32x4*)(sp + 4); }
        else { const u32x4 w = *(const u32x4*)(RB_ + (size_t)row * DM + c0); p0 = (f32x4){bflo(w.x), bfhi(w.x), bflo(w.y), bfhi(w.y)}; p1 = (f32x4){bflo(w.z), bfhi(w.z), bflo(w.w), bfhi(w.w)}; }
        const f32x4 o0 = p0 + o[2 * h], o1 = p1 + o[2 * h + 1];
        if (MODE == 2) { *(f32x4*)(OF + (size_t)row * DM + c0) = o0; *(f32x4*)(OF + (size_t)row * DM + c0 + 4) = o1; }
        else { *(u32x4*)(OB + (size_t)row * DM + c0) = pack8(o0, o1); ss += sumsq4(o0) + sumsq4(o1); }
    }
    if (MODE != 2) { ss += __shfl_xor(ss, 16); ss += __shfl_xor(ss, 32); if (gq == 0) SS[(size_t)row * 16 + cg] = ss; }
}
__device__ __forceinline__ void thin_epi_inc(const f32x4 (&o)[4], int rg, int cg, const float* SS, const float* LBT, bf16_t* Q1, bf16_t* K1, bf16_t* I1, bf16_t* SG1, unsigned short* LF) {
    const int lane = threadIdx.x & 63, li = lane & 15, gq = lane >> 4;
    const int row = MP + 16 * rg + li;
    const float rinv = row_rinv(SS, row);
#pragma unroll
    for (int h = 0; h < 2; ++h) {
        const int col = 64 * cg + 32 * h + 8 * gq, type = col >> 10, c0 = col & 1023;
        const f32x4 v0 = o[2 * h] * rinv, v1 = o[2 * h + 1] * rinv;
        const size_t off = (size_t)row * DM + c0;
        if (type == 0) *(u32x4*)(Q1 + off) = pack8(v0, v1);
        else if (type == 2) *(u32x4*)(I1 + off) = pack8(v0, v1);
        else if (type == 3) {
            f32x4 s0, s1;
#pragma unroll
            for (int e = 0; e < 4; ++e) { s0[e] = sigm(v0[e]); s1[e] = sigm(v1[e]); }
            *(u32x4*)(SG1 + off) = pack8(s0, s1);
        } else {
            const f32x4 l0 = *(const f32x4*)(LBT + c0), l1 = *(const f32x4*)(LBT + c0 + 4);
            f32x4 k0, k1; float lf[8];
#pragma unroll
            for (int e = 0; e < 4; ++e) {
                const float f0 = l0[e] + (1.f - l0[e]) * sigm(v0[e]), f1 = l1[e] + (1.f - l1[e]) * sigm(v1[e]);
                k0[e] = 1.f - f0; k1[e] = 1.f - f1; lf[e] = f0; lf[4 + e] = f1;
            }
            u32x4 lw;
            lw.x = (unsigned)f2h(lf[0]) | ((unsigned)f2h(lf[1]) << 16); lw.y = (unsigned)f2h(lf[2]) | ((unsigned)f2h(lf[3]) << 16);
            lw.z = (unsigned)f2h(lf[4]) | ((unsigned)f2h(lf[5]) << 16); lw.w = (unsigned)f2h(lf[6]) | ((unsigned)f2h(lf[7]) << 16);
            *(u32x4*)(K1 + off) = pack8(k0, k1);
            *(u32x4*)(LF + off) = lw;
        }
    }
}

constexpr int NPH = 12;
__global__ void __launch_bounds__(512, 2) fwd_kernel(Args args) {
    extern __shared__ __attribute__((aligned(16))) unsigned char lds_raw[];
    LAS unsigned char* lds = (LAS unsigned char*)lds_raw;
    const int tid = threadIdx.x, blk = blockIdx.x, G = gridDim.x;
    const int wv = __builtin_amdgcn_readfirstlane(tid >> 6);
    const Args& P = args;
    unsigned char* ws = args.ws_;
    volatile LAS unsigned* MISC = (volatile LAS unsigned*)(lds + MISC_OFF);
    for (int u = tid; u < (LDS_BYTES - RING_BYTES) / 4; u += 512) ((LAS unsigned*)(lds + RING_BYTES))[u] = 0u;
    __syncthreads();
    const int lo = args.ph_lo, hi = args.ph_hi;
    const bool multi = (hi - lo) > 1;
    XcdBarrier bar; bar.bar = (unsigned*)(ws + WS_CTL) + CW_BAR; bar.x = 0; bar.st = nullptr;
    if (multi) bar = xcd_barrier_post((unsigned*)(ws + WS_CTL) + CW_BAR, MISC + 8);
#ifndef PHASE_MASK
#define PHASE_MASK 0xFFF
#endif
#define IN(k) ((((PHASE_MASK) >> (k)) & 1) && lo <= (k) && (k) < hi)
#define SEAM(k) do { if (IN(k) && IN((k) + 1) && rep_ == ((((REPEAT_MASK) >> (k)) & 1) ? 1 : 0)) xcd_barrier(bar); } while (0)
#ifndef REPEAT_MASK
#define REPEAT_MASK 0
#endif
#define REP(k) for (int rep_ = 0; rep_ < ((((REPEAT_MASK) >> (k)) & 1) ? 2 : 1); ++rep_)
    float* SS = (float*)(ws + WS_SS);
    bf16_t* RA = (bf16_t*)(ws + WS_A); bf16_t* RB = (bf16_t*)(ws + WS_B);

    if (IN(0)) REP(0) { p0_prologue(P, lds); SEAM(0);
#ifdef XBAR_EXTRA
        for (int i_ = 0; i_ < XBAR_EXTRA; ++i_) xcd_barrier(bar);
#endif
    }
    if (IN(1)) REP(1) {
        Gemm g{RA, (const bf16_t*)(ws + WS_W_INAB), MPAD, N_INAB, DM}; StaticOrder S; S.init(MPAD, N_INAB, G, blk);
        EpiInAb E{SS, (bf16_t*)(ws + WS_B + B_Q0), (bf16_t*)(ws + WS_B + B_K0), (bf16_t*)(ws + WS_B + B_V0), (bf16_t*)(ws + WS_B + B_U0), (bf16_t*)(ws + WS_B + B_GV0),
                  (float*)(ws + WS_LNS), P.q_norm(), P.k_norm(), P.nkp(), P.nvp(), P.nks(), P.nvs()};
        gemm_phase<EpiInAb, true>(lds, g, S, E);
        SEAM(1);
    }
    if (IN(2)) REP(2) {
#ifndef P2_MASK
#define P2_MASK 15
#endif
#ifndef P2_DUP
#define P2_DUP 0
#endif
        if (P2_DUP & 1) { const int b = blk >> 6, qb = (blk >> 1) & 31, kvh = blk & 1; attn_prompt_unit(P, lds, b, qb, kvh); }
        if (P2_DUP & 2) { const int b = blk >> 6, chunk = (blk >> 1) & 31, gh = blk & 1; gmlp_unit(P, lds, b, chunk, gh); }
        if (P2_MASK & 1) { const int b = blk >> 6, qb = (blk >> 1) & 31, kvh = blk & 1; attn_prompt_unit(P, lds, b, qb, kvh); }
        if (P2_MASK & 2) { const int b = blk >> 6, chunk = (blk >> 1) & 31, gh = blk & 1; gmlp_unit(P, lds, b, chunk, gh); }
        if (P2_MASK & 4) attn_sample_block(P, lds, blk >> 1, blk & 1);
        if ((P2_MASK & 8) && wv == 1 && blk < 128) gmlp_sample_wave(P, blk);
        __syncthreads();
        SEAM(2);
    }
    if (IN(3)) REP(3) {
        if (blk < 128) { f32x4 to[4]; thin_unit<DM>(lds, RA + (size_t)MP * DM, (const bf16_t*)(ws + WS_W_OUTAB), blk >> 4, blk & 15, to);
            if (wv == 0) thin_epi_res<0>(to, blk >> 4, blk & 15, P.x_sample(), nullptr, RB + B_XB / 2, nullptr, SS); }
        Gemm g{RA, (const bf16_t*)(ws + WS_W_OUTAB), MP, DM, DM}; StaticOrder S; S.init(MP, DM, G, blk);
        EpiRes<0> E{P.x_prompt(), P.x_sample(), nullptr, RB + B_XB / 2, nullptr, SS};
        gemm_phase<EpiRes<0>, true>(lds, g, S, E);
        SEAM(3);
    }
    if (IN(4)) REP(4) {
        Gemm g{RB + B_XB / 2, (const bf16_t*)(ws + WS_W_GU0), MPAD, N_GU, DM}; StaticOrder S; S.init(MPAD, N_GU, G, blk);
        EpiGU E{SS, RB + B_HID / 2};
        gemm_phase<EpiGU, true>(lds, g, S, E);
        SEAM(4);
    }
    if (IN(5)) REP(5) {
        bf16_t* RX = (bf16_t*)P.X();
        if (blk < 128) { f32x4 to[4]; thin_unit<FF>(lds, RB + B_HID / 2 + (size_t)MP * FF, (const bf16_t*)(ws + WS_W_DN0), blk >> 4, blk & 15, to);
            if (wv == 0) thin_epi_res<1>(to, blk >> 4, blk & 15, nullptr, RB + B_XB / 2, RX, nullptr, SS); }
        Gemm g{RB + B_HID / 2, (const bf16_t*)(ws + WS_W_DN0), MP, DM, FF}; StaticOrder S; S.init(MP, DM, G, blk);
        EpiRes<1> E{nullptr, nullptr, RB + B_XB / 2, RX, nullptr, SS};
        gemm_phase<EpiRes<1>, true>(lds, g, S, E);
        SEAM(5);
    }
    if (IN(6)) REP(6) {
        const bf16_t* RX = (const bf16_t*)P.X();
        for (int tu = blk; tu < 512; tu += G) { f32x4 to[4]; thin_unit<DM>(lds, RX + (size_t)MP * DM, (const bf16_t*)(ws + WS_W_INC), tu >> 6, tu & 63, to);
            if (wv == 0) thin_epi_inc(to, tu >> 6, tu & 63, SS, (const float*)(ws + WS_LBT), RB, RB + A_BYTES / 2, RB + 2 * (A_BYTES / 2), RB + 3 * (A_BYTES / 2), (unsigned short*)(RB + 4 * (A_BYTES / 2))); }
        Gemm g{RX, (const bf16_t*)(ws + WS_W_INC), MP, N_INC, DM}; StaticOrder S; S.init(MP, N_INC, G, blk);
        EpiInC E{SS, (const float*)(ws + WS_LBT), RB, RB + A_BYTES / 2, RB + 2 * (A_BYTES / 2), RB + 3 * (A_BYTES / 2), (unsigned short*)(RB + 4 * (A_BYTES / 2))};
#ifdef P6_DUP
        gemm_phase<EpiInC, true>(lds, g, S, E);
#endif
        gemm_phase<EpiInC, true>(lds, g, S, E);
        SEAM(6);
    }
    if (IN(7)) REP(7) {
#ifndef HG_DBG
#define HG_DBG 0
#endif
        if (!(HG_DBG & 2) && blk < 32 * NSEG) { const int bh = blk / NSEG, seg = blk % NSEG; if (seg < NSEG - 1) hgrn_scan_a(P, lds, bh >> 3, bh & 7, seg); }
        if (!(HG_DBG & 4)) for (int i = 0; i < 4; ++i) { const int su = blk * 4 + i; hgrn_sample_unit(P, lds, su >> 3, su & 7); }
        SEAM(7);
    }
    if (IN(8)) REP(8) {
#ifdef HG_PROBE
        if (blk < 32 * NSEG) { const int bh = blk / NSEG, seg = blk % NSEG; hgrn_scan_b<HG_PROBE>(P, lds, bh >> 3, bh & 7, seg); }
#endif
        if (!(HG_DBG & 1)) { if (blk < 32 * NSEG) { const int bh = blk / NSEG, seg = blk % NSEG; hgrn_scan_b<0>(P, lds, bh >> 3, bh & 7, seg); } }
        else { bf16_t* MIXz = (bf16_t*)(ws + WS_A); for (size_t i = (size_t)blk * 512 + tid; i < (size_t)MP * DM / 8; i += (size_t)G * 512) *(u32x4*)(MIXz + i * 8) = (u32x4){0u, 0u, 0u, 0u}; }
        SEAM(8);
    }
    if (IN(9)) REP(9) {
        const bf16_t* RX = (const bf16_t*)P.X();
        if (blk < 128) { f32x4 to[4]; thin_unit<DM>(lds, RA + (size_t)MP * DM, (const bf16_t*)(ws + WS_W_OUTC), blk >> 4, blk & 15, to);
            if (wv == 0) thin_epi_res<1>(to, blk >> 4, blk & 15, nullptr, RX, RB + B_XB / 2, nullptr, SS); }
        Gemm g{RA, (const bf16_t*)(ws + WS_W_OUTC), MP, DM, DM}; StaticOrder S; S.init(MP, DM, G, blk);
        EpiRes<1> E{nullptr, nullptr, RX, RB + B_XB / 2, nullptr, SS};
        gemm_phase<EpiRes<1>, true>(lds, g, S, E);
        SEAM(9);
    }
    if (IN(10)) REP(10) {
        Gemm g{RB + B_XB / 2, (const bf16_t*)(ws + WS_W_GU1), MPAD, N_GU, DM}; StaticOrder S; S.init(MPAD, N_GU, G, blk);
        EpiGU E{SS, RB + B_HID / 2};
        gemm_phase<EpiGU, true>(lds, g, S, E);
        SEAM(10);
    }
    if (IN(11)) REP(11) {
        if (blk < 128) { f32x4 to[4]; thin_unit<FF>(lds, RB + B_HID / 2 + (size_t)MP * FF, (const bf16_t*)(ws + WS_W_DN1), blk >> 4, blk & 15, to);
            if (wv == 0) thin_epi_res<2>(to, blk >> 4, blk & 15, nullptr, RB + B_XB / 2, nullptr, P.X(), nullptr); }
        Gemm g{RB + B_HID / 2, (const bf16_t*)(ws + WS_W_DN1), MP, DM, FF}; StaticOrder S; S.init(MP, DM, G, blk);
        EpiRes<2> E{nullptr, nullptr, RB + B_XB / 2, nullptr, P.X(), nullptr};
        gemm_phase<EpiRes<2>, true>(lds, g, S, E);
    }
#undef IN
#undef SEAM
}
}

#ifndef NAIVE_FROM
#define NAIVE_FROM 4
#endif
#ifndef N_LAUNCH_SPLIT
#define N_LAUNCH_SPLIT 0
#endif

#if NAIVE_FROM < 4
static void naive_tail(void* const* d_in, float* out, float* ws, hipStream_t stream, int from) {
    using namespace nv;
    const float* state_hgrn = (const float*)d_in[4];
    const float* norm_mix = (const float*)d_in[5];
    const float* norm_ffn = (const float*)d_in[6];
    const float* w_in_c = (const float*)d_in[17];
    const float* c_lower_bounds = (const float*)d_in[18];
    const float* c_out_norm = (const float*)d_in[19];
    const float* w_out_c = (const float*)d_in[20];
    const float* w_gate = (const float*)d_in[21];
    const float* w_up = (const float*)d_in[22];
    const float* w_down = (const float*)d_in[23];
    float* y_prompt = out;
    float* y_sample = y_prompt + (size_t)NB * SEQ * D;
    float* st_prompt = y_sample + (size_t)DEC * D + 2 * 4 * 128 * 128 + 2 * (size_t)128 * 128 * 128 + 4 * 128 * 512 + 128 * 512;
    float* st_sample = st_prompt + (size_t)4 * 8 * 128 * 128;
    float* H = ws;
    float* Z = H + (size_t)4096 * 1024;
    float* V = Z + (size_t)4096 * 4096;
    float* MIX = V + (size_t)4096 * 512;
    float* G = MIX + (size_t)4096 * 1024;
    float* U = G + (size_t)4096 * 2816;
    (void)hipFuncSetAttribute((const void*)k_hgrn_scan, hipFuncAttributeMaxDynamicSharedMemorySize, (128 * 128 + 256) * 4);
    for (int grp = 0; grp < 5; ++grp) {
        const bool smp = (grp == 4);
        const int R = smp ? DEC : SEQ;
        float* x = smp ? y_sample : y_prompt + (size_t)grp * SEQ * D;
        const int rw = (R + 3) / 4;
        for (int l = 0; l < 2; ++l) {
            const int stage_mix = 2 * l, stage_ffn = 2 * l + 1;
            if (stage_mix >= from && l == 1) {
                k_rmsnorm<<<rw, 256, 0, stream>>>(x, norm_mix + l * D, H, R);
                k_gemm<0><<<dim3(C_IN / 64, R / 64), 256, 0, stream>>>(H, D, w_in_c, C_IN, Z, C_IN, D);
                float* O = H;
                if (!smp) {
                    k_hgrn_scan<<<8, 128, (128 * 128 + 256) * 4, stream>>>(Z, c_lower_bounds, nullptr, O, st_prompt + (size_t)grp * 8 * 128 * 128, R);
                } else {
                    for (int b = 0; b < DEC; ++b)
                        k_hgrn_scan<<<8, 128, (128 * 128 + 256) * 4, stream>>>(Z + (size_t)b * C_IN, c_lower_bounds, state_hgrn + (size_t)b * 8 * 128 * 128, O + (size_t)b * D, st_sample + (size_t)b * 8 * 128 * 128, 1);
                }
                k_hgrn_post<<<(R * 8 + 3) / 4, 256, 0, stream>>>(O, Z, c_out_norm, MIX, R);
                k_gemm<1><<<dim3(D / 64, R / 64), 256, 0, stream>>>(MIX, D, w_out_c, D, x, D, D);
            }
            if (stage_ffn >= from) {
                k_rmsnorm<<<rw, 256, 0, stream>>>(x, norm_ffn + l * D, H, R);
                k_gemm<0><<<dim3(FF / 64, R / 64), 256, 0, stream>>>(H, D, w_gate + (size_t)l * D * FF, FF, G, FF, D);
                k_gemm<0><<<dim3(FF / 64, R / 64), 256, 0, stream>>>(H, D, w_up + (size_t)l * D * FF, FF, U, FF, D);
                k_swiglu<<<(int)(((size_t)R * FF + 255) / 256), 256, 0, stream>>>(G, U, G, (size_t)R * FF);
                k_gemm<1><<<dim3(D / 64, R / 64), 256, 0, stream>>>(G, FF, w_down + (size_t)l * FF * D, D, x, D, FF);
            }
        }
    }
}

#endif

extern "C" void kernel_launch(void* const* d_in, const int* in_sizes, int n_in, void* d_out, int out_size, void* d_ws, size_t ws_size, hipStream_t stream) {
    using namespace fk;
    static int ready = 0;
    if (ready == 0) {
        ready = -1;
        if (n_in != 24 || ws_size < WS_END) { fprintf(stderr, "kernel_launch: unexpected n_in %d / ws_size %zu (need %zu)\n", n_in, ws_size, (size_t)WS_END); return; }
        if (hipFuncSetAttribute((const void*)fwd_kernel, hipFuncAttributeMaxDynamicSharedMemorySize, LDS_BYTES) != hipSuccess) { fprintf(stderr, "kernel_launch: hipFuncSetAttribute failed\n"); return; }
        int dev = 0, cus = 0, per_cu = 0;
        (void)hipGetDevice(&dev); (void)hipDeviceGetAttribute(&cus, hipDeviceAttributeMultiprocessorCount, dev);
        (void)hipOccupancyMaxActiveBlocksPerMultiprocessor(&per_cu, (const void*)fwd_kernel, 512, LDS_BYTES);
        if (cus != 256 || per_cu < 1) { fprintf(stderr, "kernel_launch: needs 256 CUs with >= 1 resident block each (cus %d, per_cu %d)\n", cus, per_cu); (void)hipGetLastError(); return; }
        ready = 1;
    }
    if (ready < 0) return;
    (void)hipMemsetAsync((char*)d_ws + WS_CTL, 0, CTL_BYTES, stream);
    Args a{};
    for (int i = 0; i < 24; ++i) a.in[i] = (const float*)d_in[i];
    a.out = (float*)d_out; a.ws_ = (unsigned char*)d_ws;
    const int last = (NAIVE_FROM >= 4) ? NPH : (NAIVE_FROM == 3 ? 10 : (NAIVE_FROM == 2 ? 6 : 4));
#if N_LAUNCH_SPLIT
    for (int p = 0; p < last; ++p) { a.ph_lo = p; a.ph_hi = p + 1; hipLaunchKernelGGL(fwd_kernel, dim3(256), dim3(512), LDS_BYTES, stream, a); }
#else
#ifdef PREFIX_PROBE
    a.ph_lo = 0; a.ph_hi = PREFIX_PROBE;
    hipLaunchKernelGGL(fwd_kernel, dim3(256), dim3(512), LDS_BYTES, stream, a);
    (void)hipMemsetAsync((char*)d_ws + WS_CTL, 0, CTL_BYTES, stream);
#endif
    a.ph_lo = 0; a.ph_hi = last;
    hipLaunchKernelGGL(fwd_kernel, dim3(256), dim3(512), LDS_BYTES, stream, a);
#endif
#if NAIVE_FROM < 4
    naive_tail(d_in, (float*)d_out, (float*)d_ws, stream, NAIVE_FROM);
#endif
}
```

Before: 1.101 ms.

## Defer weight conversions into idle blocks, drop K1 buffer, widen thin GEMM split

Several weight bf16 conversions move out of the prologue and run on blocks left idle after the tile loops of the in_ab and gate/up GEMM phases. The HGRN K1 = 1-f buffer is no longer stored; it is recomputed from the forget gate inside the scan kernels. Thin decode GEMMs now use all 256 blocks with narrower column tiles, so the row sum-of-squares stride grows to 32. Other changes: the bf16 copy of x is written straight into the output buffer and reused as the residual, Q and GV loads are prefetched in the attention and gMLP kernels, and the control memset is shortened. These cut prologue latency and memory traffic, at the cost of more register pressure and possible load imbalance.

```diff
diff --git a/kernel.hip b/kernel.hip
--- a/kernel.hip
+++ b/kernel.hip
@@ -23,18 +23,18 @@
 constexpr int NSEG = NSEG_, SEGLEN = SEQ / NSEG, CH = 32;
 
 constexpr size_t MiB = 1u << 20;
-constexpr size_t WS_CTL = 0, CTL_BYTES = MiB;
+constexpr size_t WS_CTL = 0, CTL_BYTES = MiB, CTL_ZERO_BYTES = 32768;
 constexpr size_t SZ_INAB = (size_t)N_INAB * DM * 2, SZ_SQ = (size_t)DM * DM * 2, SZ_GU = (size_t)N_GU * DM * 2, SZ_DN = (size_t)DM * FF * 2, SZ_INC = (size_t)N_INC * DM * 2;
 constexpr size_t WS_W_INAB = 1 * MiB, WS_W_OUTAB = WS_W_INAB + SZ_INAB, WS_W_GU0 = WS_W_OUTAB + SZ_SQ, WS_W_DN0 = WS_W_GU0 + SZ_GU;
 constexpr size_t WS_W_INC = WS_W_DN0 + SZ_DN, WS_W_OUTC = WS_W_INC + SZ_INC, WS_W_GU1 = WS_W_OUTC + SZ_SQ, WS_W_DN1 = WS_W_GU1 + SZ_GU;
 constexpr size_t WS_WTRIL = WS_W_DN1 + SZ_DN;
 constexpr size_t WS_SMALL = 50 * MiB;
 constexpr size_t WS_SS = WS_SMALL;
-constexpr size_t WS_LNS = WS_SS + (size_t)MPAD * 16 * 4;
+constexpr size_t WS_LNS = WS_SS + (size_t)MPAD * 32 * 4;
 constexpr size_t WS_BIAS2 = WS_LNS + (size_t)MPAD * 16 * 4;
 constexpr size_t WS_LBT = WS_BIAS2 + 8 * 128 * 4;
 constexpr size_t WS_ATOT = WS_LBT + 1024 * 4;
-constexpr size_t WS_A = 53 * MiB;
+constexpr size_t WS_A = 54 * MiB;
 constexpr size_t A_BYTES = (size_t)MPAD * DM * 2;
 constexpr size_t WS_B = WS_A + A_BYTES;
 constexpr size_t WS_END = WS_B + 5 * A_BYTES;
@@ -325,26 +325,18 @@
 __device__ __forceinline__ void p0_prologue(const Args& P, LAS unsigned char* lds) {
     const int tid = threadIdx.x, lane = tid & 63, wv = tid >> 6, blk = blockIdx.x, G = gridDim.x;
     unsigned char* ws = P.ws();
-#ifndef P0_DUP
-#define P0_DUP 0
-#endif
-    for (int dupw_ = 0; dupw_ < ((P0_DUP & 1) ? 2 : 1); ++dupw_) {
+    {
     int base = 0;
 #define WCONV(S0, S1, SRCN, GS, DST, KK, NSL, MAP) do { const int nit_ = ((NSL) / 64) * ((KK) / 64); \
         for (int i_ = (blk - base % G + G) % G; i_ < nit_; i_ += G) wconv_item(lds, S0, S1, SRCN, GS, (bf16_t*)(ws + (DST)), KK, MAP, (NSL) / 64, i_); base += nit_; } while (0)
     WCONV(P.w_in_ab(), nullptr, N_INAB, P.norm_mix(), WS_W_INAB, DM, N_INAB, 0);
     WCONV(P.w_out_ab(), nullptr, DM, nullptr, WS_W_OUTAB, DM, DM, 1);
     WCONV(P.w_gate(), P.w_up(), FF, P.norm_ffn(), WS_W_GU0, DM, N_GU, 2);
-    WCONV(P.w_down(), nullptr, DM, nullptr, WS_W_DN0, FF, DM, 1);
-    WCONV(P.w_in_c(), nullptr, N_INC, P.norm_mix() + DM, WS_W_INC, DM, N_INC, 1);
-    WCONV(P.w_out_c(), nullptr, DM, nullptr, WS_W_OUTC, DM, DM, 1);
     WCONV(P.w_gate() + (size_t)DM * FF, P.w_up() + (size_t)DM * FF, FF, P.norm_ffn() + DM, WS_W_GU1, DM, N_GU, 2);
-    WCONV(P.w_down() + (size_t)FF * DM, nullptr, DM, nullptr, WS_W_DN1, FF, DM, 1);
 #undef WCONV
     }
-    bf16_t* XB = (bf16_t*)(ws + WS_A);
+    bf16_t* XB = (bf16_t*)P.X();
     float* SS = (float*)(ws + WS_SS);
-    for (int dupx_ = 0; dupx_ < ((P0_DUP & 2) ? 2 : 1); ++dupx_)
     for (int row = blk * 8 + wv; row < MTOT; row += G * 8) {
         const float* xr = (row < MP) ? P.x_prompt() + (size_t)row * DM : P.x_sample() + (size_t)(row - MP) * DM;
         float s = 0.f;
@@ -355,7 +347,7 @@
             *(u32x2*)(XB + (size_t)row * DM + 4 * lane + 256 * j) = pack4(v);
         }
         s = wsum(s);
-        if (lane < 16) SS[(size_t)row * 16 + lane] = (lane == 0) ? s : 0.f;
+        if (lane < 32) SS[(size_t)row * 32 + lane] = (lane == 0) ? s : 0.f;
     }
     if (blk == 0) {
         float* B2 = (float*)(ws + WS_BIAS2);
@@ -369,10 +361,22 @@
     }
 }
 
+__device__ __forceinline__ void wconv_deferred(const Args& P, LAS unsigned char* lds, int which, int first) {
+    const int blk = blockIdx.x, G = gridDim.x, nb = G - first, me = blk - first;
+    if (me < 0) return;
+    unsigned char* ws = P.ws();
+    if (which == 0) { for (int i = me; i < 16 * 44; i += nb) wconv_item(lds, P.w_down(), nullptr, DM, nullptr, (bf16_t*)(ws + WS_W_DN0), FF, 1, 16, i); }
+    else if (which == 1) {
+        for (int i = me; i < 64 * 16; i += nb) wconv_item(lds, P.w_in_c(), nullptr, N_INC, P.norm_mix() + DM, (bf16_t*)(ws + WS_W_INC), DM, 1, 64, i);
+        for (int i = me; i < 16 * 16; i += nb) wconv_item(lds, P.w_out_c(), nullptr, DM, nullptr, (bf16_t*)(ws + WS_W_OUTC), DM, 1, 16, i);
+    } else { for (int i = me; i < 16 * 44; i += nb) wconv_item(lds, P.w_down() + (size_t)FF * DM, nullptr, DM, nullptr, (bf16_t*)(ws + WS_W_DN1), FF, 1, 16, i); }
+}
+
 __device__ __forceinline__ float row_rinv(const float* SS, int row) {
-    const f32x4* p = (const f32x4*)(SS + (size_t)row * 16);
-    const f32x4 a = p[0], b = p[1], c = p[2], d = p[3];
-    const float s = ((a[0] + a[1]) + (a[2] + a[3])) + ((b[0] + b[1]) + (b[2] + b[3])) + ((c[0] + c[1]) + (c[2] + c[3])) + ((d[0] + d[1]) + (d[2] + d[3]));
+    const f32x4* p = (const f32x4*)(SS + (size_t)row * 32);
+    float s = 0.f;
+#pragma unroll
+    for (int i = 0; i < 8; ++i) { const f32x4 a = p[i]; s += (a[0] + a[1]) + (a[2] + a[3]); }
     return rsqrtf(s * (1.f / DM) + EPS);
 }
 __device__ __forceinline__ float sum4(f32x4 v) { return (v[0] + v[1]) + (v[2] + v[3]); }
@@ -489,7 +493,7 @@
                 }
                 if (MODE != 2) {
                     ss += __shfl_xor(ss, 16); ss += __shfl_xor(ss, 32);
-                    if (fq == 0) SS[(size_t)row * 16 + u.pn * 4 + wc] = ss;
+                    if (fq == 0) SS[(size_t)row * 32 + u.pn * 4 + wc] = ss;
                 }
             }
             asm volatile("" ::: "memory");
@@ -548,16 +552,15 @@
                         *(u32x4*)(SG1 + off) = pack8(s0, s1);
                     } else {
                         const f32x4 l0 = *(const f32x4*)(LBT + c0), l1 = *(const f32x4*)(LBT + c0 + 4);
-                        f32x4 k0, k1; u32x4 lw;
+                        u32x4 lw;
                         float lf[8];
 #pragma unroll
                         for (int e = 0; e < 4; ++e) {
                             const float f0 = l0[e] + (1.f - l0[e]) * sigm(v0[e]), f1 = l1[e] + (1.f - l1[e]) * sigm(v1[e]);
-                            k0[e] = 1.f - f0; k1[e] = 1.f - f1; lf[e] = f0; lf[4 + e] = f1;
+                            lf[e] = f0; lf[4 + e] = f1;
                         }
                         lw.x = (unsigned)f2h(lf[0]) | ((unsigned)f2h(lf[1]) << 16); lw.y = (unsigned)f2h(lf[2]) | ((unsigned)f2h(lf[3]) << 16);
                         lw.z = (unsigned)f2h(lf[4]) | ((unsigned)f2h(lf[5]) << 16); lw.w = (unsigned)f2h(lf[6]) | ((unsigned)f2h(lf[7]) << 16);
-                        *(u32x4*)(K1 + off) = pack8(k0, k1);
                         *(u32x4*)(LF + off) = lw;
                     }
                 }
@@ -576,6 +579,9 @@
     LAS float* B2 = (LAS float*)(lds + 36864 + 33280);
     LAS float* SK = B2 + 512;
     const int rowbase = b * SEQ + qb * 128 - 128;
+    bf16x8 qn0, qn1;
+    const bf16_t* qbase = Q + ((size_t)b * SEQ + qb * 128 + 64 * (w & 1) + li) * 512 + (4 * kvh + (w >> 1)) * 64 + 8 * gq;
+    qn0 = *(const bf16x8*)(qbase); qn1 = *(const bf16x8*)(qbase + 32);
 #pragma unroll
     for (int i = 0; i < 4; ++i) {
         const int p = tid + 512 * i, j = p >> 3, ch = p & 7;
@@ -599,8 +605,8 @@
         const int a = 4 * (w & 1) + a4;
         const size_t qrow = (size_t)b * SEQ + qb * 128 + 16 * a + li;
         bf16x8 qf[2];
-#pragma unroll
-        for (int ks = 0; ks < 2; ++ks) qf[ks] = *(const bf16x8*)(Q + qrow * 512 + h * 64 + 32 * ks + 8 * gq);
+        qf[0] = qn0; qf[1] = qn1;
+        { const int an = a4 < 3 ? a4 + 1 : a4; qn0 = *(const bf16x8*)(qbase + (size_t)(16 * an) * 512); qn1 = *(const bf16x8*)(qbase + (size_t)(16 * an) * 512 + 32); }
         const int sb0 = 2 * (a >> 1);
         f32x4 st[10];
 #pragma unroll
@@ -662,6 +668,9 @@
     const int gi = w >> 1, grp = 4 * ghalf + gi;
     LAS bf16_t* VTg = (LAS bf16_t*)(lds + 1024 + gi * 17408);
     const int r0 = b * SEQ + chunk * 128;
+    u32x4 gwa[8];
+#pragma unroll
+    for (int i = 0; i < 8; ++i) { const int p = (w & 1) * 512 + lane + 64 * i, s = p >> 3, ch = p & 7; gwa[i] = *(const u32x4*)(GV + (size_t)(r0 + s) * 512 + grp * 64 + ch * 8); }
     if (tid < 128) {
         const float* p = LNS + (size_t)(r0 + tid) * 16;
         float s1 = 0.f, s2 = 0.f;
@@ -672,10 +681,10 @@
     }
     __syncthreads();
     const bool lastc = (chunk == SEQ / 128 - 1);
-#pragma unroll 2
+#pragma unroll
     for (int i = 0; i < 8; ++i) {
         const int p = (w & 1) * 512 + lane + 64 * i, s = p >> 3, ch = p & 7;
-        const u32x4 gw = *(const u32x4*)(GV + (size_t)(r0 + s) * 512 + grp * 64 + ch * 8);
+        const u32x4 gw = gwa[i];
         const float mean = STAT[2 * s], rstd = STAT[2 * s + 1];
         const f32x4 g0 = *(const f32x4*)(P.gmlp_ln_g() + grp * 64 + ch * 8), g1 = *(const f32x4*)(P.gmlp_ln_g() + grp * 64 + ch * 8 + 4);
         const f32x4 b0 = *(const f32x4*)(P.gmlp_ln_b() + grp * 64 + ch * 8), b1 = *(const f32x4*)(P.gmlp_ln_b() + grp * 64 + ch * 8 + 4);
@@ -876,18 +885,18 @@
     for (int db = 0; db < 8; ++db) Sacc[db] = (f32x4){0.f, 0.f, 0.f, 0.f};
     float C0 = 1.f, C1 = 1.f;
     constexpr int NSB = SEGLEN / 128;
-    unsigned fr[16], kr[16], ir[16];
-#pragma unroll
-    for (int j = 0; j < 16; ++j) { const size_t off = (rowseg + (size_t)(NSB - 1) * 128 + 16 * rg + j) * DM + col2; fr[j] = *(const unsigned*)(F1 + off); kr[j] = *(const unsigned*)(K1 + off); ir[j] = *(const unsigned*)(I1 + off); }
+    unsigned fr[16], ir[16];
+#pragma unroll
+    for (int j = 0; j < 16; ++j) { const size_t off = (rowseg + (size_t)(NSB - 1) * 128 + 16 * rg + j) * DM + col2; fr[j] = *(const unsigned*)(F1 + off); ir[j] = *(const unsigned*)(I1 + off); }
     for (int sb = NSB - 1; sb >= 0; --sb) {
-        float e0[16], e1[16]; unsigned kk[16], vv[16];
+        float e0[16], e1[16], k0f[16], k1f[16]; unsigned vv[16];
         { float p0 = 1.f, p1 = 1.f;
 #pragma unroll
-          for (int j = 15; j >= 0; --j) { e0[j] = p0; e1[j] = p1; p0 *= h2f((unsigned short)(fr[j] & 0xffffu)); p1 *= h2f((unsigned short)(fr[j] >> 16)); kk[j] = kr[j]; vv[j] = ir[j]; }
+          for (int j = 15; j >= 0; --j) { const float f0 = h2f((unsigned short)(fr[j] & 0xffffu)), f1 = h2f((unsigned short)(fr[j] >> 16)); e0[j] = p0; e1[j] = p1; p0 *= f0; p1 *= f1; k0f[j] = 1.f - f0; k1f[j] = 1.f - f1; vv[j] = ir[j]; }
           *(LAS f32x2*)(TOT + rg * 128 + 2 * dp) = (f32x2){p0, p1}; }
         { const int nsb = sb > 0 ? sb - 1 : sb;
 #pragma unroll
-          for (int j = 0; j < 16; ++j) { const size_t off = (rowseg + (size_t)nsb * 128 + 16 * rg + j) * DM + col2; fr[j] = *(const unsigned*)(F1 + off); kr[j] = *(const unsigned*)(K1 + off); ir[j] = *(const unsigned*)(I1 + off); } }
+          for (int j = 0; j < 16; ++j) { const size_t off = (rowseg + (size_t)nsb * 128 + 16 * rg + j) * DM + col2; fr[j] = *(const unsigned*)(F1 + off); ir[j] = *(const unsigned*)(I1 + off); } }
         __syncthreads();
         float g0 = C0, g1 = C1, t0 = 1.f, t1 = 1.f;
 #pragma unroll
@@ -897,8 +906,8 @@
 #pragma unroll
             for (int jj = 0; jj < 8; ++jj) {
                 const int ja = 2 * jj, jb = 2 * jj + 1;
-                k0w[jj] = cvt_pk_bf16(bflo(kk[ja]) * (e0[ja] * g0), bflo(kk[jb]) * (e0[jb] * g0));
-                k1w[jj] = cvt_pk_bf16(bfhi(kk[ja]) * (e1[ja] * g1), bfhi(kk[jb]) * (e1[jb] * g1));
+                k0w[jj] = cvt_pk_bf16(k0f[ja] * (e0[ja] * g0), k0f[jb] * (e0[jb] * g0));
+                k1w[jj] = cvt_pk_bf16(k1f[ja] * (e1[ja] * g1), k1f[jb] * (e1[jb] * g1));
                 v0w[jj] = (vv[ja] & 0xffffu) | (vv[jb] << 16);
                 v1w[jj] = (vv[ja] >> 16) | (vv[jb] & 0xffff0000u);
             }
@@ -962,21 +971,21 @@
     constexpr int NCH = (MODE == 2) ? 1 : SEGLEN / CH;
     const int ot = tid >> 4, oe = (tid & 15) * 8;
     const f32x4 wn0 = *(const f32x4*)(P.c_out_norm() + oe), wn1 = *(const f32x4*)(P.c_out_norm() + oe + 4);
-    unsigned fr[4], kr[4], qr[4], ir[4]; u32x4 sgr;
-#pragma unroll
-    for (int j = 0; j < 4; ++j) { const size_t off = (rowseg + 4 * rg + j) * DM + col2; fr[j] = *(const unsigned*)(F1 + off); kr[j] = *(const unsigned*)(K1 + off); ir[j] = *(const unsigned*)(I1 + off); qr[j] = *(const unsigned*)(Q1 + off); }
+    unsigned fr[4], qr[4], ir[4]; u32x4 sgr;
+#pragma unroll
+    for (int j = 0; j < 4; ++j) { const size_t off = (rowseg + 4 * rg + j) * DM + col2; fr[j] = *(const unsigned*)(F1 + off); ir[j] = *(const unsigned*)(I1 + off); qr[j] = *(const unsigned*)(Q1 + off); }
     sgr = *(const u32x4*)(SG1 + (rowseg + ot) * DM + h * 128 + oe);
     for (int c = 0; c < NCH; ++c) {
         const size_t row0 = rowseg + (size_t)c * CH;
-        float a0[4], a1[4]; unsigned kk[4], qq[4], vv[4];
+        float a0[4], a1[4], k0f[4], k1f[4]; unsigned qq[4], vv[4];
         { float p0 = 1.f, p1 = 1.f;
 #pragma unroll
-          for (int j = 0; j < 4; ++j) { p0 *= h2f((unsigned short)(fr[j] & 0xffffu)); p1 *= h2f((unsigned short)(fr[j] >> 16)); a0[j] = p0; a1[j] = p1; kk[j] = kr[j]; qq[j] = qr[j]; vv[j] = ir[j]; }
+          for (int j = 0; j < 4; ++j) { const float f0 = h2f((unsigned short)(fr[j] & 0xffffu)), f1 = h2f((unsigned short)(fr[j] >> 16)); p0 *= f0; p1 *= f1; a0[j] = p0; a1[j] = p1; k0f[j] = 1.f - f0; k1f[j] = 1.f - f1; qq[j] = qr[j]; vv[j] = ir[j]; }
           *(LAS f32x2*)(TOT + rg * 128 + 2 * dp) = (f32x2){p0, p1}; }
         const u32x4 sgc = sgr;
         { const size_t nrow = row0 + ((c + 1 < NCH) ? CH : 0);
 #pragma unroll
-          for (int j = 0; j < 4; ++j) { const size_t off = (nrow + 4 * rg + j) * DM + col2; fr[j] = *(const unsigned*)(F1 + off); kr[j] = *(const unsigned*)(K1 + off); ir[j] = *(const unsigned*)(I1 + off); qr[j] = *(const unsigned*)(Q1 + off); }
+          for (int j = 0; j < 4; ++j) { const size_t off = (nrow + 4 * rg + j) * DM + col2; fr[j] = *(const unsigned*)(F1 + off); ir[j] = *(const unsigned*)(I1 + off); qr[j] = *(const unsigned*)(Q1 + off); }
           sgr = *(const u32x4*)(SG1 + (nrow + ot) * DM + h * 128 + oe); }
         __syncthreads();
         float g0 = 1.f, g1 = 1.f, t0 = 1.f, t1 = 1.f;
@@ -988,7 +997,7 @@
 #pragma unroll
             for (int j = 0; j < 4; ++j) {
                 const float A0 = a0[j] * g0, A1 = a1[j] * g1, r0 = __builtin_amdgcn_rcpf(A0), r1 = __builtin_amdgcn_rcpf(A1);
-                const float kt0 = bflo(kk[j]) * r0, kt1 = bfhi(kk[j]) * r1;
+                const float kt0 = k0f[j] * r0, kt1 = k1f[j] * r1;
                 const int t = 4 * rg + j;
                 *(LAS unsigned*)(QT + t * 136 + 2 * dp) = cvt_pk_bf16(bflo(qq[j]) * A0, bfhi(qq[j]) * A1);
                 *(LAS unsigned*)(KT + t * 136 + 2 * dp) = cvt_pk_bf16(kt0, kt1);
@@ -1078,7 +1087,7 @@
     const size_t row = (size_t)MP + b;
     if (tid < 128) {
         const size_t off = row * DM + h * 128 + tid;
-        fv[tid] = h2f(LF[off]); kv[tid] = bf2f(K1[off]); qv[tid] = bf2f(Q1[off]); iv[tid] = bf2f(I1[off]);
+        fv[tid] = h2f(LF[off]); kv[tid] = 1.f - fv[tid]; qv[tid] = bf2f(Q1[off]); iv[tid] = bf2f(I1[off]);
     }
     __syncthreads();
     const int e4 = tid & 31, dg = tid >> 5;
@@ -1112,55 +1121,55 @@
 }
 
 
-template <int K>
-__device__ __forceinline__ void thin_unit(LAS unsigned char* lds, const bf16_t* A  , const bf16_t* Bt, int rg, int cg, f32x4 (&out)[4]) {
+template <int K, int NB>
+__device__ __forceinline__ void thin_unit(LAS unsigned char* lds, const bf16_t* A  , const bf16_t* Bt, int rg, int cg, f32x4 (&out)[NB]) {
     const int tid = threadIdx.x, lane = tid & 63, w = __builtin_amdgcn_readfirstlane(tid >> 6), li = lane & 15, gq = lane >> 4;
     constexpr int KW = K / 8, NKS = KW / 32;
     const bf16_t* ap = A + (size_t)(16 * rg + li) * K + w * KW + 8 * gq;
-    const bf16_t* bp = Bt + (size_t)(64 * cg + li) * K + w * KW + 8 * gq;
-    f32x4 acc[4];
-#pragma unroll
-    for (int nb = 0; nb < 4; ++nb) acc[nb] = (f32x4){0.f, 0.f, 0.f, 0.f};
+    const bf16_t* bp = Bt + (size_t)(16 * NB * cg + li) * K + w * KW + 8 * gq;
+    f32x4 acc[NB];
+#pragma unroll
+    for (int nb = 0; nb < NB; ++nb) acc[nb] = (f32x4){0.f, 0.f, 0.f, 0.f};
 #pragma unroll
     for (int ks = 0; ks < NKS; ++ks) {
         const bf16x8 af = *(const bf16x8*)(ap + 32 * ks);
 #pragma unroll
-        for (int nb = 0; nb < 4; ++nb) {
+        for (int nb = 0; nb < NB; ++nb) {
             const bf16x8 bf = *(const bf16x8*)(bp + (size_t)(16 * nb) * K + 32 * ks);
             acc[nb] = mfma16(bf, af, acc[nb]);
         }
     }
     LAS f32x4* PART = (LAS f32x4*)lds;
 #pragma unroll
-    for (int nb = 0; nb < 4; ++nb) PART[(w * 4 + nb) * 64 + lane] = acc[nb];
+    for (int nb = 0; nb < NB; ++nb) PART[(w * NB + nb) * 64 + lane] = acc[nb];
     __syncthreads();
     if (w == 0) {
 #pragma unroll
-        for (int nb = 0; nb < 4; ++nb) {
+        for (int nb = 0; nb < NB; ++nb) {
             f32x4 s = PART[nb * 64 + lane];
 #pragma unroll
-            for (int p = 1; p < 8; ++p) s += PART[(p * 4 + nb) * 64 + lane];
+            for (int p = 1; p < 8; ++p) s += PART[(p * NB + nb) * 64 + lane];
             out[nb] = s;
         }
     }
     __syncthreads();
 }
 template <int MODE>
-__device__ __forceinline__ void thin_epi_res(const f32x4 (&o)[4], int rg, int cg, const float* xin_s, const bf16_t* RB_, bf16_t* OB, float* OF, float* SS) {
+__device__ __forceinline__ void thin_epi_res(const f32x4 (&o)[2], int rg, int cg, const float* xin_s, const bf16_t* RB_, bf16_t* OB, float* OF, float* SS) {
     const int lane = threadIdx.x & 63, li = lane & 15, gq = lane >> 4;
     const int row = MP + 16 * rg + li;
-    float ss = 0.f;
-#pragma unroll
-    for (int h = 0; h < 2; ++h) {
-        const int c0 = 64 * cg + 32 * h + 8 * gq;
-        f32x4 p0, p1;
-        if (MODE == 0) { const float* sp = xin_s + (size_t)(16 * rg + li) * DM + c0; p0 = *(const f32x4*)sp; p1 = *(const f32x4*)(sp + 4); }
-        else { const u32x4 w = *(const u32x4*)(RB_ + (size_t)row * DM + c0); p0 = (f32x4){bflo(w.x), bfhi(w.x), bflo(w.y), bfhi(w.y)}; p1 = (f32x4){bflo(w.z), bfhi(w.z), bflo(w.w), bfhi(w.w)}; }
-        const f32x4 o0 = p0 + o[2 * h], o1 = p1 + o[2 * h + 1];
-        if (MODE == 2) { *(f32x4*)(OF + (size_t)row * DM + c0) = o0; *(f32x4*)(OF + (size_t)row * DM + c0 + 4) = o1; }
-        else { *(u32x4*)(OB + (size_t)row * DM + c0) = pack8(o0, o1); ss += sumsq4(o0) + sumsq4(o1); }
-    }
-    if (MODE != 2) { ss += __shfl_xor(ss, 16); ss += __shfl_xor(ss, 32); if (gq == 0) SS[(size_t)row * 16 + cg] = ss; }
+    const int c0 = 32 * cg + 8 * gq;
+    f32x4 p0, p1;
+    if (MODE == 0) { const float* sp = xin_s + (size_t)(16 * rg + li) * DM + c0; p0 = *(const f32x4*)sp; p1 = *(const f32x4*)(sp + 4); }
+    else { const u32x4 w = *(const u32x4*)(RB_ + (size_t)row * DM + c0); p0 = (f32x4){bflo(w.x), bfhi(w.x), bflo(w.y), bfhi(w.y)}; p1 = (f32x4){bflo(w.z), bfhi(w.z), bflo(w.w), bfhi(w.w)}; }
+    const f32x4 o0 = p0 + o[0], o1 = p1 + o[1];
+    if (MODE == 2) { *(f32x4*)(OF + (size_t)row * DM + c0) = o0; *(f32x4*)(OF + (size_t)row * DM + c0 + 4) = o1; }
+    else {
+        *(u32x4*)(OB + (size_t)row * DM + c0) = pack8(o0, o1);
+        float ss = sumsq4(o0) + sumsq4(o1);
+        ss += __shfl_xor(ss, 16); ss += __shfl_xor(ss, 32);
+        if (gq == 0) SS[(size_t)row * 32 + cg] = ss;
+    }
 }
 __device__ __forceinline__ void thin_epi_inc(const f32x4 (&o)[4], int rg, int cg, const float* SS, const float* LBT, bf16_t* Q1, bf16_t* K1, bf16_t* I1, bf16_t* SG1, unsigned short* LF) {
     const int lane = threadIdx.x & 63, li = lane & 15, gq = lane >> 4;
@@ -1180,16 +1189,15 @@
             *(u32x4*)(SG1 + off) = pack8(s0, s1);
         } else {
             const f32x4 l0 = *(const f32x4*)(LBT + c0), l1 = *(const f32x4*)(LBT + c0 + 4);
-            f32x4 k0, k1; float lf[8];
+            float lf[8];
 #pragma unroll
             for (int e = 0; e < 4; ++e) {
                 const float f0 = l0[e] + (1.f - l0[e]) * sigm(v0[e]), f1 = l1[e] + (1.f - l1[e]) * sigm(v1[e]);
-                k0[e] = 1.f - f0; k1[e] = 1.f - f1; lf[e] = f0; lf[4 + e] = f1;
+                lf[e] = f0; lf[4 + e] = f1;
             }
             u32x4 lw;
             lw.x = (unsigned)f2h(lf[0]) | ((unsigned)f2h(lf[1]) << 16); lw.y = (unsigned)f2h(lf[2]) | ((unsigned)f2h(lf[3]) << 16);
             lw.z = (unsigned)f2h(lf[4]) | ((unsigned)f2h(lf[5]) << 16); lw.w = (unsigned)f2h(lf[6]) | ((unsigned)f2h(lf[7]) << 16);
-            *(u32x4*)(K1 + off) = pack8(k0, k1);
             *(u32x4*)(LF + off) = lw;
         }
     }
@@ -1228,10 +1236,11 @@
 #endif
     }
     if (IN(1)) REP(1) {
-        Gemm g{RA, (const bf16_t*)(ws + WS_W_INAB), MPAD, N_INAB, DM}; StaticOrder S; S.init(MPAD, N_INAB, G, blk);
+        Gemm g{(const bf16_t*)P.X(), (const bf16_t*)(ws + WS_W_INAB), MPAD, N_INAB, DM}; StaticOrder S; S.init(MPAD, N_INAB, G, blk);
         EpiInAb E{SS, (bf16_t*)(ws + WS_B + B_Q0), (bf16_t*)(ws + WS_B + B_K0), (bf16_t*)(ws + WS_B + B_V0), (bf16_t*)(ws + WS_B + B_U0), (bf16_t*)(ws + WS_B + B_GV0),
                   (float*)(ws + WS_LNS), P.q_norm(), P.k_norm(), P.nkp(), P.nvp(), P.nks(), P.nvs()};
         gemm_phase<EpiInAb, true>(lds, g, S, E);
+        wconv_deferred(P, lds, 0, 455 - 256);
         SEAM(1);
     }
     if (IN(2)) REP(2) {
@@ -1251,23 +1260,24 @@
         SEAM(2);
     }
     if (IN(3)) REP(3) {
-        if (blk < 128) { f32x4 to[4]; thin_unit<DM>(lds, RA + (size_t)MP * DM, (const bf16_t*)(ws + WS_W_OUTAB), blk >> 4, blk & 15, to);
-            if (wv == 0) thin_epi_res<0>(to, blk >> 4, blk & 15, P.x_sample(), nullptr, RB + B_XB / 2, nullptr, SS); }
+        { f32x4 to[2]; thin_unit<DM, 2>(lds, RA + (size_t)MP * DM, (const bf16_t*)(ws + WS_W_OUTAB), blk >> 5, blk & 31, to);
+            if (wv == 0) thin_epi_res<1>(to, blk >> 5, blk & 31, nullptr, (const bf16_t*)P.X(), RB + B_XB / 2, nullptr, SS); }
         Gemm g{RA, (const bf16_t*)(ws + WS_W_OUTAB), MP, DM, DM}; StaticOrder S; S.init(MP, DM, G, blk);
-        EpiRes<0> E{P.x_prompt(), P.x_sample(), nullptr, RB + B_XB / 2, nullptr, SS};
-        gemm_phase<EpiRes<0>, true>(lds, g, S, E);
+        EpiRes<1> E{nullptr, nullptr, (const bf16_t*)P.X(), RB + B_XB / 2, nullptr, SS};
+        gemm_phase<EpiRes<1>, true>(lds, g, S, E);
         SEAM(3);
     }
     if (IN(4)) REP(4) {
         Gemm g{RB + B_XB / 2, (const bf16_t*)(ws + WS_W_GU0), MPAD, N_GU, DM}; StaticOrder S; S.init(MPAD, N_GU, G, blk);
         EpiGU E{SS, RB + B_HID / 2};
         gemm_phase<EpiGU, true>(lds, g, S, E);
+        wconv_deferred(P, lds, 1, 1430 - 5 * 256);
         SEAM(4);
     }
     if (IN(5)) REP(5) {
         bf16_t* RX = (bf16_t*)P.X();
-        if (blk < 128) { f32x4 to[4]; thin_unit<FF>(lds, RB + B_HID / 2 + (size_t)MP * FF, (const bf16_t*)(ws + WS_W_DN0), blk >> 4, blk & 15, to);
-            if (wv == 0) thin_epi_res<1>(to, blk >> 4, blk & 15, nullptr, RB + B_XB / 2, RX, nullptr, SS); }
+        { f32x4 to[2]; thin_unit<FF, 2>(lds, RB + B_HID / 2 + (size_t)MP * FF, (const bf16_t*)(ws + WS_W_DN0), blk >> 5, blk & 31, to);
+            if (wv == 0) thin_epi_res<1>(to, blk >> 5, blk & 31, nullptr, RB + B_XB / 2, RX, nullptr, SS); }
         Gemm g{RB + B_HID / 2, (const bf16_t*)(ws + WS_W_DN0), MP, DM, FF}; StaticOrder S; S.init(MP, DM, G, blk);
         EpiRes<1> E{nullptr, nullptr, RB + B_XB / 2, RX, nullptr, SS};
         gemm_phase<EpiRes<1>, true>(lds, g, S, E);
@@ -1275,7 +1285,7 @@
     }
     if (IN(6)) REP(6) {
         const bf16_t* RX = (const bf16_t*)P.X();
-        for (int tu = blk; tu < 512; tu += G) { f32x4 to[4]; thin_unit<DM>(lds, RX + (size_t)MP * DM, (const bf16_t*)(ws + WS_W_INC), tu >> 6, tu & 63, to);
+        for (int tu = blk; tu < 512; tu += G) { f32x4 to[4]; thin_unit<DM, 4>(lds, RX + (size_t)MP * DM, (const bf16_t*)(ws + WS_W_INC), tu >> 6, tu & 63, to);
             if (wv == 0) thin_epi_inc(to, tu >> 6, tu & 63, SS, (const float*)(ws + WS_LBT), RB, RB + A_BYTES / 2, RB + 2 * (A_BYTES / 2), RB + 3 * (A_BYTES / 2), (unsigned short*)(RB + 4 * (A_BYTES / 2))); }
         Gemm g{RX, (const bf16_t*)(ws + WS_W_INC), MP, N_INC, DM}; StaticOrder S; S.init(MP, N_INC, G, blk);
         EpiInC E{SS, (const float*)(ws + WS_LBT), RB, RB + A_BYTES / 2, RB + 2 * (A_BYTES / 2), RB + 3 * (A_BYTES / 2), (unsigned short*)(RB + 4 * (A_BYTES / 2))};
@@ -1303,8 +1313,8 @@
     }
     if (IN(9)) REP(9) {
         const bf16_t* RX = (const bf16_t*)P.X();
-        if (blk < 128) { f32x4 to[4]; thin_unit<DM>(lds, RA + (size_t)MP * DM, (const bf16_t*)(ws + WS_W_OUTC), blk >> 4, blk & 15, to);
-            if (wv == 0) thin_epi_res<1>(to, blk >> 4, blk & 15, nullptr, RX, RB + B_XB / 2, nullptr, SS); }
+        { f32x4 to[2]; thin_unit<DM, 2>(lds, RA + (size_t)MP * DM, (const bf16_t*)(ws + WS_W_OUTC), blk >> 5, blk & 31, to);
+            if (wv == 0) thin_epi_res<1>(to, blk >> 5, blk & 31, nullptr, RX, RB + B_XB / 2, nullptr, SS); }
         Gemm g{RA, (const bf16_t*)(ws + WS_W_OUTC), MP, DM, DM}; StaticOrder S; S.init(MP, DM, G, blk);
         EpiRes<1> E{nullptr, nullptr, RX, RB + B_XB / 2, nullptr, SS};
         gemm_phase<EpiRes<1>, true>(lds, g, S, E);
@@ -1314,11 +1324,12 @@
         Gemm g{RB + B_XB / 2, (const bf16_t*)(ws + WS_W_GU1), MPAD, N_GU, DM}; StaticOrder S; S.init(MPAD, N_GU, G, blk);
         EpiGU E{SS, RB + B_HID / 2};
         gemm_phase<EpiGU, true>(lds, g, S, E);
+        wconv_deferred(P, lds, 2, 1430 - 5 * 256);
         SEAM(10);
     }
     if (IN(11)) REP(11) {
-        if (blk < 128) { f32x4 to[4]; thin_unit<FF>(lds, RB + B_HID / 2 + (size_t)MP * FF, (const bf16_t*)(ws + WS_W_DN1), blk >> 4, blk & 15, to);
-            if (wv == 0) thin_epi_res<2>(to, blk >> 4, blk & 15, nullptr, RB + B_XB / 2, nullptr, P.X(), nullptr); }
+        { f32x4 to[2]; thin_unit<FF, 2>(lds, RB + B_HID / 2 + (size_t)MP * FF, (const bf16_t*)(ws + WS_W_DN1), blk >> 5, blk & 31, to);
+            if (wv == 0) thin_epi_res<2>(to, blk >> 5, blk & 31, nullptr, RB + B_XB / 2, nullptr, P.X(), nullptr); }
         Gemm g{RB + B_HID / 2, (const bf16_t*)(ws + WS_W_DN1), MP, DM, FF}; StaticOrder S; S.init(MP, DM, G, blk);
         EpiRes<2> E{nullptr, nullptr, RB + B_XB / 2, nullptr, P.X(), nullptr};
         gemm_phase<EpiRes<2>, true>(lds, g, S, E);
@@ -1406,7 +1417,7 @@
         ready = 1;
     }
     if (ready < 0) return;
-    (void)hipMemsetAsync((char*)d_ws + WS_CTL, 0, CTL_BYTES, stream);
+    (void)hipMemsetAsync((char*)d_ws + WS_CTL, 0, CTL_ZERO_BYTES, stream);
     Args a{};
     for (int i = 0; i < 24; ++i) a.in[i] = (const float*)d_in[i];
     a.out = (float*)d_out; a.ws_ = (unsigned char*)d_ws;
```

New measurement: 1.061 ms. 1.04x faster.
